# Kernel tuning notes

Hardware: AMD Instinct MI355X
Metric: run time of the kernel (lower is better)

## Reference

```python
"""Two trunk layers of a hybrid diffusion / flow-matching backbone, one inference step.

Group (i) context pass:  x_prompt (BATCH, SEQ, D_MODEL) -> y_prompt (BATCH, SEQ, D_MODEL).
Group (ii) denoising:    x_sample (DEC_BATCH, DEC_SEQ, D_MODEL) latent grid tokens, c (DEC_BATCH, D_MODEL),
                         cached per-layer context tensors for PAST_LEN context tokens -> y_sample.

Each layer: adaLN-modulated parallel head groups [2-D neighbourhood attention | bidirectional mLSTM |
GQA with per-head qk RMS-norm and 2-D axial rotary] reading one combined input projection and merged by one
output projection, then an expert-choice SwiGLU mixture of experts; post-LayerNorm with DeepNorm scaling.

Returned tuple (y_prompt, y_sample, new_na_k, new_na_v, new_gqa_k, new_gqa_v, new_mlstm_c, new_mlstm_n, new_mlstm_m):
  y_prompt     (BATCH, SEQ, D_MODEL)
  y_sample     (DEC_BATCH, DEC_SEQ, D_MODEL)
  new_na_k     (BATCH, DEPTH, SEQ, NA_HEADS, HEAD_DIM)       neighbourhood-attention context keys
  new_na_v     (BATCH, DEPTH, SEQ, NA_HEADS, HEAD_DIM)       neighbourhood-attention context values
  new_gqa_k    (BATCH, DEPTH, SEQ, GQA_KV_HEADS, HEAD_DIM)   GQA context keys (RMS-normalised, no rotary)
  new_gqa_v    (BATCH, DEPTH, SEQ, GQA_KV_HEADS, HEAD_DIM)
  new_mlstm_c  (BATCH, DEPTH, 2, ML_HEADS, HEAD_DIM, HEAD_DIM) final context matrix memory [fwd, bwd], axes [key, value]
  new_mlstm_n  (BATCH, DEPTH, 2, ML_HEADS, HEAD_DIM)         final context normaliser state
  new_mlstm_m  (BATCH, DEPTH, 2, ML_HEADS)                   final context running-max stabiliser
The cache_* / state_* inputs use the same layouts with leading dim DEC_BATCH and PAST_LEN context tokens.
"""
import jax
import jax.numpy as jnp
from jax import lax

D_MODEL = 1024
BATCH = 16
SEQ = 256
DEPTH = 2
DEC_BATCH = 2
DEC_SEQ = 2048
PAST_LEN = 256

GRID_W = 64
HEAD_DIM = 64
NA_HEADS = 6
NA_WIN_ROWS = 8
NA_WIN_COLS = 16
ML_HEADS = 4
ML_CHUNK = 64
GQA_HEADS = 6
GQA_KV_HEADS = 2
Q_BLOCK = 128
ROPE_THETA = 10000.0
N_EXPERTS = 16
EC_CAPACITY = 2
EXPERT_HIDDEN = 2816
NORM_EPS = 1e-6
NA_W = NA_HEADS * HEAD_DIM
ML_W = ML_HEADS * HEAD_DIM
GQA_W = GQA_HEADS * HEAD_DIM
GQA_KV_W = GQA_KV_HEADS * HEAD_DIM
MIX_W = NA_W + ML_W + GQA_W
N_GATES = 4 * ML_HEADS
PROJ_SIZES = (NA_W, NA_W, NA_W, ML_W, ML_W, ML_W, ML_W, N_GATES, GQA_W, GQA_KV_W, GQA_KV_W)
PROJ_W = 3 * NA_W + 4 * ML_W + N_GATES + GQA_W + 2 * GQA_KV_W
DEEPNORM_ALPHA = (2 * DEPTH) ** 0.25
DEEPNORM_BETA = (8 * DEPTH) ** -0.25
ATTN_SCALE = HEAD_DIM ** -0.5
F32 = jnp.float32


def layer_norm(x, g, b):
    xf = x.astype(F32)
    mu = jnp.mean(xf, -1, keepdims=True)
    var = jnp.mean(jnp.square(xf - mu), -1, keepdims=True)
    return ((xf - mu) * lax.rsqrt(var + NORM_EPS) * g + b).astype(x.dtype)


def rms_norm(x, g):
    xf = x.astype(F32)
    return (xf * lax.rsqrt(jnp.mean(xf * xf, -1, keepdims=True) + NORM_EPS) * g).astype(x.dtype)


def adaln_modulation(cond, ada_w, ada_b):
    m = jax.nn.silu(cond) @ ada_w + ada_b
    return jnp.split(m, 6, axis=-1)


def modulate(x, shift, scale):
    return x * (1.0 + scale[:, None, :]) + shift[:, None, :]


def heads(a):
    return a.reshape(*a.shape[:-1], a.shape[-1] // HEAD_DIM, HEAD_DIM)


def split_projection(z):
    parts, start = [], 0
    for size in PROJ_SIZES:
        parts.append(z[..., start:start + size])
        start += size
    return parts


def axial_rope(n_tokens):
    t = jnp.arange(n_tokens)
    row = (t // GRID_W).astype(F32)
    col = (t % GRID_W).astype(F32)
    half = HEAD_DIM // 2
    inv = ROPE_THETA ** (-jnp.arange(0, half, 2, dtype=F32) / half)
    ang_r = row[:, None] * inv
    ang_c = col[:, None] * inv
    ang = jnp.concatenate([ang_r, ang_r, ang_c, ang_c], -1)
    return jnp.cos(ang), jnp.sin(ang)


def rotate_half(x):
    x1, x2 = jnp.split(x, 2, -1)
    return jnp.concatenate([-x2, x1], -1)


def apply_axial_rope(x, cos, sin):
    xf = x.astype(F32)
    xr, xc = jnp.split(xf, 2, -1)
    rot = jnp.concatenate([rotate_half(xr), rotate_half(xc)], -1)
    return (xf * cos[:, None, :] + rot * sin[:, None, :]).astype(x.dtype)


def dense_attention(q, k, v):
    B, S, Hq, d = q.shape
    Hk = k.shape[2]
    qg = q.reshape(B, S, Hk, Hq // Hk, d)
    s = jnp.einsum('bqhgd,bkhd->bhgqk', qg, k).astype(F32) * ATTN_SCALE
    p = jax.nn.softmax(s, -1).astype(v.dtype)
    o = jnp.einsum('bhgqk,bkhd->bqhgd', p, v)
    return o.reshape(B, S, Hq * d)


def neighbourhood_attention(q, k, v, rpb, ctx_k, ctx_v):
    B, L, H, d = q.shape
    rows = L // GRID_W
    kr = min(NA_WIN_ROWS, rows)
    kc = NA_WIN_COLS
    r = jnp.arange(rows)
    row_start = jnp.clip(r - kr // 2, 0, rows - kr)
    row_idx = row_start[:, None] + jnp.arange(kr)
    cq = jnp.arange(GRID_W)
    col_start = jnp.clip(cq - kc // 2, 0, GRID_W - kc)
    ck = jnp.arange(GRID_W)
    in_win = (ck[None, :] >= col_start[:, None]) & (ck[None, :] < col_start[:, None] + kc)
    dr = row_idx - r[:, None]
    dc = jnp.clip(ck[None, :] - cq[:, None], -(kc - 1), kc - 1)
    bias = rpb[:, dr[:, None, :, None] + NA_WIN_ROWS - 1, dc[None, :, None, :] + NA_WIN_COLS - 1]
    bias = jnp.transpose(bias, (1, 2, 0, 3, 4)).astype(F32)
    qg = q.reshape(B, rows, GRID_W, H, d)
    kg = k.reshape(B, rows, GRID_W, H, d)[:, row_idx]
    vg = v.reshape(B, rows, GRID_W, H, d)[:, row_idx]
    s_loc = jnp.einsum('brwhd,brjkhd->brwhjk', qg, kg).astype(F32) * ATTN_SCALE + bias[None]
    s_loc = jnp.where(in_win[None, None, :, None, None, :], s_loc, -jnp.inf)
    s_ctx = jnp.einsum('brwhd,bphd->brwhp', qg, ctx_k).astype(F32) * ATTN_SCALE
    n_loc = kr * GRID_W
    s = jnp.concatenate([s_loc.reshape(B, rows, GRID_W, H, n_loc), s_ctx], -1)
    p = jax.nn.softmax(s, -1).astype(v.dtype)
    p_loc = p[..., :n_loc].reshape(B, rows, GRID_W, H, kr, GRID_W)
    p_ctx = p[..., n_loc:]
    o = jnp.einsum('brwhjk,brjkhd->brwhd', p_loc, vg) + jnp.einsum('brwhp,bphd->brwhd', p_ctx, ctx_v)
    return o.reshape(B, L, H * d)


def gqa_latent(q, k, v, ctx_k, ctx_v):
    B, L, Hq, d = q.shape
    Hk = k.shape[2]
    keys = jnp.concatenate([ctx_k, k], 1)
    vals = jnp.concatenate([ctx_v, v], 1)
    qb = q.reshape(B, L // Q_BLOCK, Q_BLOCK, Hk, Hq // Hk, d).transpose(1, 0, 2, 3, 4, 5)

    def block(qi):
        s = jnp.einsum('bqhgd,bkhd->bhgqk', qi, keys).astype(F32) * ATTN_SCALE
        p = jax.nn.softmax(s, -1).astype(vals.dtype)
        return jnp.einsum('bhgqk,bkhd->bqhgd', p, vals)

    o = lax.map(block, qb)
    return o.transpose(1, 0, 2, 3, 4, 5).reshape(B, L, Hq * d)


def mlstm_chunked(q, k, v, log_i, log_f, c0, n0, m0):
    B, H, L, d = q.shape
    T = ML_CHUNK
    nc = L // T

    def to_chunks(a):
        return jnp.moveaxis(a.reshape(B, H, nc, T, *a.shape[3:]), 2, 0)

    xs = tuple(to_chunks(a) for a in (q, k, v, log_i, log_f))
    causal = jnp.tril(jnp.ones((T, T), bool))

    def step(carry, inp):
        c, n, m = carry
        qc, kc, vc, ic, fc = inp
        b = jnp.cumsum(fc, -1)
        dmat = b[..., :, None] - b[..., None, :] + ic[..., None, :]
        dmat = jnp.where(causal, dmat, -jnp.inf)
        m_inter = b + m[..., None]
        m_j = jnp.maximum(m_inter, jnp.max(dmat, -1))
        w = jnp.exp(dmat - m_j[..., None])
        decay = jnp.exp(m_inter - m_j)
        qk = jnp.einsum('bhjd,bhsd->bhjs', qc, kc) * w
        num = decay[..., None] * jnp.einsum('bhjk,bhkv->bhjv', qc, c) + jnp.einsum('bhjs,bhsv->bhjv', qk, vc)
        den = decay * jnp.einsum('bhjk,bhk->bhj', qc, n) + jnp.sum(qk, -1)
        h = num / jnp.maximum(jnp.abs(den), jnp.exp(-m_j))[..., None]
        b_last = b[..., -1]
        g = b_last[..., None] - b + ic
        m_new = jnp.maximum(b_last + m, jnp.max(g, -1))
        ws = jnp.exp(g - m_new[..., None])
        d_last = jnp.exp(b_last + m - m_new)
        c_new = d_last[..., None, None] * c + jnp.einsum('bhs,bhsk,bhsv->bhkv', ws, kc, vc)
        n_new = d_last[..., None] * n + jnp.einsum('bhs,bhsk->bhk', ws, kc)
        return (c_new, n_new, m_new), h

    (c, n, m), h = lax.scan(step, (c0, n0, m0), xs)
    h = jnp.moveaxis(h, 0, 2).reshape(B, H, L, d)
    return h, c, n, m


def mlstm_mix(ml, norm_g, c0, n0, m0):
    q, k, v, o, g = ml
    gi_f, gf_f, gi_b, gf_b = [jnp.swapaxes(a, 1, 2) for a in jnp.split(g.astype(F32), 4, -1)]
    c0, n0, m0 = c0.astype(F32), n0.astype(F32), m0.astype(F32)
    h_f, cf, nf, mf = mlstm_chunked(q, k, v, gi_f, jax.nn.log_sigmoid(gf_f), c0[:, 0], n0[:, 0], m0[:, 0])
    flip = lambda a: jnp.flip(a, 2)
    h_b, cb, nb, mb = mlstm_chunked(flip(q), flip(k), flip(v), flip(gi_b), jax.nn.log_sigmoid(flip(gf_b)),
                                    c0[:, 1], n0[:, 1], m0[:, 1])
    h = h_f + flip(h_b)
    mu = jnp.mean(h, -1, keepdims=True)
    var = jnp.mean(jnp.square(h - mu), -1, keepdims=True)
    h = (h - mu) * lax.rsqrt(var + NORM_EPS)
    B, H, L, d = h.shape
    h = jnp.swapaxes(h, 1, 2).reshape(B, L, H * d) * norm_g
    out = (h * jax.nn.sigmoid(o.astype(F32))).astype(o.dtype)
    return out, (jnp.stack([cf, cb], 1), jnp.stack([nf, nb], 1), jnp.stack([mf, mb], 1))


def mixer_inputs(h, w_in, b_gate, qk_norm_g):
    z = h @ w_in
    na_q, na_k, na_v, ml_q, ml_k, ml_v, ml_o, ml_g, gq_q, gq_k, gq_v = split_projection(z)
    to_bhld = lambda a: jnp.swapaxes(heads(a), 1, 2).astype(F32)
    na = (heads(na_q), heads(na_k), heads(na_v))
    ml = (to_bhld(ml_q), to_bhld(ml_k) * ATTN_SCALE, to_bhld(ml_v), ml_o, ml_g + b_gate)
    gq = (rms_norm(heads(gq_q), qk_norm_g[0]), rms_norm(heads(gq_k), qk_norm_g[1]), heads(gq_v))
    return na, ml, gq


def context_mixers(h, w_in, b_gate, qk_norm_g, ml_norm_g):
    na, ml, gq = mixer_inputs(h, w_in, b_gate, qk_norm_g)
    B = h.shape[0]
    zc = jnp.zeros((B, 2, ML_HEADS, HEAD_DIM, HEAD_DIM), F32)
    zn = jnp.zeros((B, 2, ML_HEADS, HEAD_DIM), F32)
    zm = jnp.zeros((B, 2, ML_HEADS), F32)
    out_a = dense_attention(*na)
    out_b, (sc, sn, sm) = mlstm_mix(ml, ml_norm_g, zc, zn, zm)
    out_c = dense_attention(*gq)
    mixed = jnp.concatenate([out_a, out_b, out_c], -1)
    return mixed, (na[1], na[2], gq[1], gq[2], sc, sn, sm)


def latent_mixers(h, w_in, b_gate, qk_norm_g, ml_norm_g, rpb, ck_a, cv_a, ck_c, cv_c, sc, sn, sm):
    na, ml, gq = mixer_inputs(h, w_in, b_gate, qk_norm_g)
    out_a = neighbourhood_attention(na[0], na[1], na[2], rpb, ck_a, cv_a)
    out_b, _ = mlstm_mix(ml, ml_norm_g, sc, sn, sm)
    cos, sin = axial_rope(h.shape[1])
    out_c = gqa_latent(apply_axial_rope(gq[0], cos, sin), apply_axial_rope(gq[1], cos, sin), gq[2], ck_c, cv_c)
    return jnp.concatenate([out_a, out_b, out_c], -1)


def expert_choice_ffn(x, router_w, w_gate, w_up, w_down):
    n = x.shape[0]
    cap = EC_CAPACITY * n // N_EXPERTS
    aff = jax.nn.softmax((x @ router_w).astype(F32), -1)
    g, idx = lax.top_k(aff.T, cap)
    xe = x[idx]
    hid = jax.nn.silu(jnp.einsum('ecd,edf->ecf', xe, w_gate)) * jnp.einsum('ecd,edf->ecf', xe, w_up)
    ye = jnp.einsum('ecf,efd->ecd', hid, w_down) * g[..., None].astype(x.dtype)
    return jnp.zeros_like(x).at[idx.reshape(-1)].add(ye.reshape(-1, x.shape[-1]))


def finish_layer(x, mixed, mods, w_out, ln_g, ln_b, router_w, w_gate, w_up, w_down):
    _, _, gate1, shift2, scale2, gate2 = mods
    x = layer_norm(DEEPNORM_ALPHA * x + gate1[:, None, :] * (mixed @ w_out), ln_g[0], ln_b[0])
    h = modulate(x, shift2, scale2)
    ffn = jax.vmap(expert_choice_ffn, in_axes=(0, None, None, None, None))(h, router_w, w_gate, w_up, w_down)
    return layer_norm(DEEPNORM_ALPHA * x + gate2[:, None, :] * ffn, ln_g[1], ln_b[1])


def setup_inputs(seed: int = 0) -> dict:
    key = jax.random.key(seed)
    ks = jax.random.split(key, 32)

    def nrm(i, shape, scale=1.0):
        return scale * jax.random.normal(ks[i], shape, F32)

    f_bias = jnp.linspace(3.0, 6.0, ML_HEADS, dtype=F32)
    b_gate = jnp.concatenate([nrm(13, (DEPTH, ML_HEADS), 0.1), f_bias + nrm(14, (DEPTH, ML_HEADS), 0.1),
                              nrm(15, (DEPTH, ML_HEADS), 0.1), f_bias + nrm(16, (DEPTH, ML_HEADS), 0.1)], -1)
    return {
        'x_prompt': nrm(0, (BATCH, SEQ, D_MODEL)),
        'x_sample': nrm(1, (DEC_BATCH, DEC_SEQ, D_MODEL)),
        'c': nrm(2, (DEC_BATCH, D_MODEL)),
        'cache_na_k': nrm(3, (DEC_BATCH, DEPTH, PAST_LEN, NA_HEADS, HEAD_DIM)),
        'cache_na_v': nrm(4, (DEC_BATCH, DEPTH, PAST_LEN, NA_HEADS, HEAD_DIM)),
        'cache_gqa_k': nrm(5, (DEC_BATCH, DEPTH, PAST_LEN, GQA_KV_HEADS, HEAD_DIM)),
        'cache_gqa_v': nrm(6, (DEC_BATCH, DEPTH, PAST_LEN, GQA_KV_HEADS, HEAD_DIM)),
        'state_mlstm_c': nrm(7, (DEC_BATCH, DEPTH, 2, ML_HEADS, HEAD_DIM, HEAD_DIM), 0.1),
        'state_mlstm_n': nrm(8, (DEC_BATCH, DEPTH, 2, ML_HEADS, HEAD_DIM), 0.1),
        'state_mlstm_m': nrm(9, (DEC_BATCH, DEPTH, 2, ML_HEADS)),
        'c_ctx': nrm(10, (D_MODEL,)),
        'ada_w': nrm(11, (DEPTH, D_MODEL, 6 * D_MODEL), 0.5 * D_MODEL ** -0.5),
        'ada_b': nrm(12, (DEPTH, 6 * D_MODEL), 0.02),
        'w_in': nrm(17, (DEPTH, D_MODEL, PROJ_W), D_MODEL ** -0.5),
        'b_gate': b_gate,
        'w_out': nrm(18, (DEPTH, MIX_W, D_MODEL), DEEPNORM_BETA * MIX_W ** -0.5),
        'na_rpb': nrm(19, (DEPTH, NA_HEADS, 2 * NA_WIN_ROWS - 1, 2 * NA_WIN_COLS - 1), 0.1),
        'qk_norm_g': 1.0 + nrm(20, (DEPTH, 2, HEAD_DIM), 0.1),
        'ml_norm_g': 1.0 + nrm(21, (DEPTH, ML_W), 0.1),
        'ln_g': 1.0 + nrm(22, (DEPTH, 2, D_MODEL), 0.1),
        'ln_b': nrm(23, (DEPTH, 2, D_MODEL), 0.02),
        'router_w': nrm(24, (DEPTH, D_MODEL, N_EXPERTS), D_MODEL ** -0.5),
        'w_gate': nrm(25, (DEPTH, N_EXPERTS, D_MODEL, EXPERT_HIDDEN), D_MODEL ** -0.5),
        'w_up': nrm(26, (DEPTH, N_EXPERTS, D_MODEL, EXPERT_HIDDEN), D_MODEL ** -0.5),
        'w_down': nrm(27, (DEPTH, N_EXPERTS, EXPERT_HIDDEN, D_MODEL), DEEPNORM_BETA * EXPERT_HIDDEN ** -0.5),
    }


def reference(x_prompt, x_sample, c, cache_na_k, cache_na_v, cache_gqa_k, cache_gqa_v,
              state_mlstm_c, state_mlstm_n, state_mlstm_m, c_ctx, ada_w, ada_b, w_in, b_gate,
              w_out, na_rpb, qk_norm_g, ml_norm_g, ln_g, ln_b, router_w, w_gate, w_up, w_down):
    xp = x_prompt
    collected = [[] for _ in range(7)]
    for l in range(DEPTH):
        mods = adaln_modulation(c_ctx[None, :], ada_w[l], ada_b[l])
        h = modulate(xp, mods[0], mods[1])
        mixed, ctx_tensors = context_mixers(h, w_in[l], b_gate[l], qk_norm_g[l], ml_norm_g[l])
        for lst, t in zip(collected, ctx_tensors):
            lst.append(t)
        xp = finish_layer(xp, mixed, mods, w_out[l], ln_g[l], ln_b[l], router_w[l], w_gate[l], w_up[l], w_down[l])
    y_prompt = xp
    new_na_k, new_na_v, new_gqa_k, new_gqa_v, new_mlstm_c, new_mlstm_n, new_mlstm_m = [
        jnp.stack(lst, 1).astype(x_prompt.dtype) for lst in collected]

    xs = x_sample
    for l in range(DEPTH):
        mods = adaln_modulation(c, ada_w[l], ada_b[l])
        h = modulate(xs, mods[0], mods[1])
        mixed = latent_mixers(h, w_in[l], b_gate[l], qk_norm_g[l], ml_norm_g[l], na_rpb[l],
                              cache_na_k[:, l], cache_na_v[:, l], cache_gqa_k[:, l], cache_gqa_v[:, l],
                              state_mlstm_c[:, l], state_mlstm_n[:, l], state_mlstm_m[:, l])
        xs = finish_layer(xs, mixed, mods, w_out[l], ln_g[l], ln_b[l], router_w[l], w_gate[l], w_up[l], w_down[l])
    y_sample = xs
    return (y_prompt, y_sample, new_na_k, new_na_v, new_gqa_k, new_gqa_v, new_mlstm_c, new_mlstm_n, new_mlstm_m)
```

## Files before the change

kernel.hip:

```cpp
#ifndef EMU
#include <hip/hip_runtime.h>
#define DEV __device__ __forceinline__
#else
#define DEV static inline __attribute__((always_inline))
#endif
#include <stdint.h>
#include <stddef.h>

#ifndef CFG_D
#define CFG_D 1024
#define CFG_BATCH 16
#define CFG_SEQ 256
#define CFG_DEC_BATCH 2
#define CFG_DEC_SEQ 2048
#define CFG_PAST 256
#define CFG_EH 2816
#endif
constexpr int D = CFG_D, BATCH = CFG_BATCH, SEQ = CFG_SEQ, DEC_BATCH = CFG_DEC_BATCH, DEC_SEQ = CFG_DEC_SEQ, PAST = CFG_PAST, EH = CFG_EH;
constexpr int DEPTH = 2, HD = 64, NAH = 6, MLH = 4, GQH = 6, GQKV = 2, NEXP = 16, GRIDW = 64;
constexpr int NP = BATCH * SEQ, NS = DEC_BATCH * DEC_SEQ, NT = NP + NS, NCOND = 1 + DEC_BATCH;
constexpr int PROJ_W = 2832, MIXW = 1024;
constexpr int CAP_P = SEQ / 8, CAP_S = DEC_SEQ / 8, SLOTS = BATCH * CAP_P + DEC_BATCH * CAP_S;
constexpr int ROWS = DEC_SEQ / GRIDW, KR = ROWS < 8 ? ROWS : 8, KC = 16;
constexpr int NCH_P = SEQ / 64, NCH_S = DEC_SEQ / 64;
constexpr float ALPHA = 1.41421356237309515f;
constexpr float ATT_SCALE = 0.125f;
constexpr float EPS = 1e-6f;
static_assert(SLOTS % 256 == 0 && NP % 256 == 0 && NS % 256 == 0 && SEQ % 256 == 0 && DEC_SEQ % 256 == 0, "tile divisibility");
static_assert(D % 256 == 0 && EH % 128 == 0 && PAST % 64 == 0, "tile divisibility");

typedef unsigned short bf16_t;
typedef short s8v __attribute__((ext_vector_type(8)));
typedef short s4v __attribute__((ext_vector_type(4)));
typedef float f16v __attribute__((ext_vector_type(16)));
typedef float f4v __attribute__((ext_vector_type(4)));
typedef unsigned u4v __attribute__((ext_vector_type(4)));
typedef unsigned u2v __attribute__((ext_vector_type(2)));

enum { I_XP = 0, I_XS, I_C, I_CNAK, I_CNAV, I_CGQK, I_CGQV, I_SC, I_SN, I_SM, I_CCTX, I_ADAW, I_ADAB, I_WIN, I_BGATE, I_WOUT, I_RPB, I_QKG, I_MLG,
       I_LNG, I_LNB, I_RW, I_WG, I_WU, I_WD, N_IN };

constexpr size_t O_YP = 0;
constexpr size_t O_YS = O_YP + (size_t)NP * D;
constexpr size_t O_NAK = O_YS + (size_t)NS * D;
constexpr size_t O_NAV = O_NAK + (size_t)BATCH * DEPTH * SEQ * NAH * HD;
constexpr size_t O_GQK = O_NAV + (size_t)BATCH * DEPTH * SEQ * NAH * HD;
constexpr size_t O_GQV = O_GQK + (size_t)BATCH * DEPTH * SEQ * GQKV * HD;
constexpr size_t O_MC = O_GQV + (size_t)BATCH * DEPTH * SEQ * GQKV * HD;
constexpr size_t O_MN = O_MC + (size_t)BATCH * DEPTH * 2 * MLH * HD * HD;
constexpr size_t O_MM = O_MN + (size_t)BATCH * DEPTH * 2 * MLH * HD;
constexpr size_t O_END = O_MM + (size_t)BATCH * DEPTH * 2 * MLH;

constexpr size_t al256(size_t x) { return (x + 255) & ~(size_t)255; }
constexpr size_t WS_BAR = 0;
constexpr size_t WS_BAR_BYTES = 32768;
constexpr size_t WS_MODS = WS_BAR + WS_BAR_BYTES;
constexpr size_t WS_ROPE = al256(WS_MODS + (size_t)DEPTH * NCOND * 6 * D * 4);
constexpr size_t WS_CNAK = al256(WS_ROPE + 64 * 16 * 2 * 4);
constexpr size_t WS_CNAV = al256(WS_CNAK + (size_t)DEC_BATCH * DEPTH * PAST * NAH * HD * 2);
constexpr size_t WS_CGQK = al256(WS_CNAV + (size_t)DEC_BATCH * DEPTH * PAST * NAH * HD * 2);
constexpr size_t WS_CGQV = al256(WS_CGQK + (size_t)DEC_BATCH * DEPTH * PAST * GQKV * HD * 2);
constexpr size_t WS_XBUF = al256(WS_CGQV + (size_t)DEC_BATCH * DEPTH * PAST * GQKV * HD * 2);
constexpr size_t WS_HMOD = al256(WS_XBUF + (size_t)NT * D * 4);
constexpr size_t WS_GATES = al256(WS_HMOD + (size_t)NT * D * 2);
constexpr size_t WS_NAQ = al256(WS_GATES + (size_t)NT * 16 * 4);
constexpr size_t WS_NAK = al256(WS_NAQ + (size_t)NT * 384 * 2);
constexpr size_t WS_NAV = al256(WS_NAK + (size_t)NT * 384 * 2);
constexpr size_t WS_MLQ = al256(WS_NAV + (size_t)NT * 384 * 2);
constexpr size_t WS_MLK = al256(WS_MLQ + (size_t)NT * 256 * 2);
constexpr size_t WS_MLV = al256(WS_MLK + (size_t)NT * 256 * 2);
constexpr size_t WS_MLO = al256(WS_MLV + (size_t)NT * 256 * 2);
constexpr size_t WS_GQQ = al256(WS_MLO + (size_t)NT * 256 * 2);
constexpr size_t WS_GQK = al256(WS_GQQ + (size_t)NT * 384 * 2);
constexpr size_t WS_GQV = al256(WS_GQK + (size_t)NT * 128 * 2);
constexpr size_t WS_MIXED = al256(WS_GQV + (size_t)NT * 128 * 2);
constexpr size_t WS_U = al256(WS_MIXED + (size_t)NT * MIXW * 2);
constexpr size_t WS_X1 = al256(WS_U + (size_t)NT * D * 4);
constexpr size_t WS_H2 = al256(WS_X1 + (size_t)NT * D * 4);
constexpr size_t WS_AFF = al256(WS_H2 + (size_t)NT * D * 2);
constexpr size_t WS_IDX = al256(WS_AFF + (size_t)NT * 16 * 4);
constexpr size_t WS_GSEL = al256(WS_IDX + (size_t)NEXP * SLOTS * 4);
constexpr size_t WS_TOKSLOT = al256(WS_GSEL + (size_t)NEXP * SLOTS * 4);
constexpr size_t WS_HID = al256(WS_TOKSLOT + (size_t)NT * 16 * 4);
constexpr size_t WS_YE = al256(WS_HID + (size_t)NEXP * SLOTS * EH * 2);
constexpr int ML_NU = 2048, ML_AG = 2112;
constexpr int MLSUM_STRIDE = 2048 + 64 + 64;
constexpr int N_MLSUM = (BATCH * NCH_P + DEC_BATCH * NCH_S) * MLH * 2;
constexpr size_t WS_MLSUM = al256(WS_YE + (size_t)NEXP * SLOTS * D * 2);
constexpr int PART_STRIDE = 256 * 64 + 512;
constexpr int N_PART = DEC_BATCH * GQH * (DEC_SEQ / 256) * 2;
constexpr size_t WS_PART = al256(WS_MLSUM + (size_t)N_MLSUM * MLSUM_STRIDE * 4);
constexpr size_t WS_TOTAL = al256(WS_PART + (size_t)N_PART * PART_STRIDE * 4);

struct Params {
    const float* in[N_IN];
    float* out;
    char* ws;
    int ph0, ph1;
};

DEV float bf2f(bf16_t s) { unsigned u = ((unsigned)s) << 16; return __builtin_bit_cast(float, u); }
DEV bf16_t f2bf(float f) {
#ifdef EMU
    unsigned u = __builtin_bit_cast(unsigned, f); u += 0x7fffu + ((u >> 16) & 1u); return (bf16_t)(u >> 16);
#else
    return __builtin_bit_cast(bf16_t, (__bf16)f);
#endif
}
DEV unsigned pack2(float a, float b) {
#ifdef EMU
    return (unsigned)f2bf(a) | ((unsigned)f2bf(b) << 16);
#else
    typedef __bf16 b2 __attribute__((ext_vector_type(2))); b2 r; r[0] = (__bf16)a; r[1] = (__bf16)b; return __builtin_bit_cast(unsigned, r);
#endif
}
DEV float fexp(float x) {
#ifdef EMU
    return expf(x);
#else
    return __expf(x);
#endif
}
DEV float fexp2(float x) {
#ifdef EMU
    return exp2f(x);
#else
    return __builtin_amdgcn_exp2f(x);
#endif
}
DEV float frcp(float x) {
#ifdef EMU
    return 1.f / x;
#else
    return __builtin_amdgcn_rcpf(x);
#endif
}
DEV float sigmoidf_(float x) { return frcp(1.f + fexp(-x)); }
DEV float siluf_(float x) { return x * frcp(1.f + fexp(-x)); }
DEV float flog(float x) {
#ifdef EMU
    return logf(x);
#else
    return __logf(x);
#endif
}
DEV float frsqrt(float x) {
#ifdef EMU
    return 1.f / sqrtf(x);
#else
    return __builtin_amdgcn_rsqf(x);
#endif
}
DEV float logsigmoidf_(float x) { return fminf(x, 0.f) - flog(1.f + fexp(-fabsf(x))); }
DEV f16v mfma32(s8v a, s8v b, f16v c) {
#ifdef EMU
    return emu_mfma_32x32x16_bf16(a, b, c);
#else
    typedef __bf16 bf8 __attribute__((ext_vector_type(8)));
    return __builtin_amdgcn_mfma_f32_32x32x16_bf16(__builtin_bit_cast(bf8, a), __builtin_bit_cast(bf8, b), c, 0, 0, 0);
#endif
}
DEV s4v lds_tr16(const void* p) {
#ifdef EMU
    return emu_ds_read_tr16_b64(p);
#else
    typedef s4v __attribute__((address_space(3))) * lp;
    return __builtin_amdgcn_ds_read_tr16_b64_v4i16((lp)(p));
#endif
}
#ifdef EMU
DEV float wave_sum(float v) { for (int m = 32; m >= 1; m >>= 1) v += __shfl_xor(v, m); return v; }
#else
template <int CTRL, int RM> DEV float dpp_f(float v) { return __builtin_bit_cast(float, __builtin_amdgcn_update_dpp(0, __builtin_bit_cast(int, v), CTRL, RM, 0xF, false)); }
DEV float wave_sum(float v) {
    v += dpp_f<0xB1, 0xF>(v); v += dpp_f<0x4E, 0xF>(v); v += dpp_f<0x141, 0xF>(v); v += dpp_f<0x140, 0xF>(v);
    v += dpp_f<0x142, 0xA>(v); v += dpp_f<0x143, 0xC>(v);
    return __builtin_bit_cast(float, __builtin_amdgcn_readlane(__builtin_bit_cast(int, v), 63));
}
#endif
DEV float wave_max(float v) { for (int m = 32; m >= 1; m >>= 1) v = fmaxf(v, __shfl_xor(v, m)); return v; }
DEV f16v f16zero() { f16v z; for (int i = 0; i < 16; ++i) z[i] = 0.f; return z; }

#ifdef EMU
#define VGPR_PIN(x) do {} while (0)
#define SGPR_PIN(x) do {} while (0)
#define SCHED_FENCE() do {} while (0)
#define CFENCE() do {} while (0)
#else
#define SCHED_FENCE() __builtin_amdgcn_sched_barrier(0)
#define SGPR_PIN(x) asm volatile("" : "+s"(x))
#define VGPR_PIN(x) asm volatile("" : "+v"(x))
#define CFENCE() asm volatile("" ::: "memory")
#endif
#ifdef EMU
DEV int get_tid() { return (int)threadIdx.x; }
#else
DEV int get_tid() { int t = threadIdx.x; asm volatile("" : "+v"(t)); return t; }
#endif
struct UnitIter { int i, end, step; };
DEV UnitIter unit_iter(int NU) {
    const int G = (int)gridDim.x, b = (int)blockIdx.x;
    UnitIter it;
#ifndef XCD_MODE
#define XCD_MODE 0
#endif
    if ((G & 7) == 0 && (NU & 7) == 0) { const int W = G >> 3, x = XCD_MODE ? b / W : b & 7, j = XCD_MODE ? b % W : b >> 3, C = NU >> 3; it.i = x * C + j; it.end = (x + 1) * C; it.step = W; }
    else { it.i = b; it.end = NU; it.step = G; }
    return it;
}
DEV int tok_cond(int t) { return t < NP ? 0 : 1 + (t - NP) / DEC_SEQ; }

#ifndef EMU
#define XB_TMO      128
#define XB_XCNT(j)  (256  + 64 * (j))
#define XB_XSUB(j)  (1280 + 64 * (j))
#define XB_XGEN(j)  (2304 + 64 * (j))
#define XB_TOP      3328
#define XB_TOPGEN   3392
#define XCD_BAR_WORDS 3456
#define XB_SPIN_CAP (1u << 20)
#define LAS __attribute__((address_space(3)))
__device__ __forceinline__ unsigned xb_ld(unsigned* p)              { return __hip_atomic_load(p, __ATOMIC_RELAXED, __HIP_MEMORY_SCOPE_AGENT); }
__device__ __forceinline__ unsigned xb_add(unsigned* p, unsigned v) { return __hip_atomic_fetch_add(p, v, __ATOMIC_RELAXED, __HIP_MEMORY_SCOPE_AGENT); }
__device__ __forceinline__ unsigned xb_xcc_id() { return (unsigned)__builtin_amdgcn_s_getreg((3 << 11) | 20) & 0xFu; }
#define XB_SPIN(cond, bar) do { unsigned _sp = 0; while (cond) { __builtin_amdgcn_s_sleep(1); \
    if ((++_sp & 255u) == 0u) { if (xb_ld(&(bar)[XB_TMO])) break; if (_sp > XB_SPIN_CAP) { atomicAdd(&(bar)[XB_TMO], 1u); break; } } } } while (0)
struct XcdBarrier { unsigned* bar; unsigned x; volatile LAS unsigned* st; };
__device__ __forceinline__ XcdBarrier xcd_barrier_post(unsigned* bar, volatile LAS unsigned* st) {
    XcdBarrier b; b.bar = bar; b.x = xb_xcc_id(); b.st = st;
    if (threadIdx.x == 0) (void)xb_add(&bar[XB_XCNT(b.x)], 1u);
    return b;
}
__device__ __forceinline__ void xcd_barrier_complete(unsigned* bar, unsigned x, unsigned& nloc, unsigned& nx) {
    const unsigned G = gridDim.x * gridDim.y * gridDim.z;
    unsigned sum, cnt, mine, sp = 0u;
    for (;;) {
        sum = 0u; cnt = 0u; mine = 0u;
#pragma unroll
        for (unsigned j = 0; j < 16; ++j) { const unsigned c = xb_ld(&bar[XB_XCNT(j)]); sum += c; cnt += (c > 0u) ? 1u : 0u; mine = (j == x) ? c : mine; }
        if (sum == G) break;
        __builtin_amdgcn_s_sleep(1);
        if ((++sp & 255u) == 0u) { if (xb_ld(&bar[XB_TMO])) break; if (sp > XB_SPIN_CAP) { atomicAdd(&bar[XB_TMO], 1u); break; } }
    }
    nloc = mine > 0u ? mine : 1u; nx = cnt > 0u ? cnt : 1u;
}
__device__ __forceinline__ void xcd_barrier(const XcdBarrier& b) {
    asm volatile("s_waitcnt vmcnt(0)" ::: "memory");
    __syncthreads();
    if (threadIdx.x == 0) {
        unsigned* bar = b.bar;
        __builtin_amdgcn_s_waitcnt(0);
        unsigned nloc = b.st[0], nx = b.st[1];
        if (nloc == 0u) { xcd_barrier_complete(bar, b.x, nloc, nx); b.st[0] = nloc; b.st[1] = nx; }
        const unsigned old = xb_add(&bar[XB_XSUB(b.x)], 1u);
        const unsigned gen = old / nloc;
        if (old + 1u == (gen + 1u) * nloc) {
            __builtin_amdgcn_fence(__ATOMIC_RELEASE, "agent");
            asm volatile("s_waitcnt vmcnt(0)" ::: "memory");
            const unsigned og = xb_add(&bar[XB_TOP], 1u);
            const unsigned tg = og / nx;
            if (og + 1u == (tg + 1u) * nx) xb_add(&bar[XB_TOPGEN], 1u);
            else XB_SPIN(xb_ld(&bar[XB_TOPGEN]) == tg, bar);
            __builtin_amdgcn_fence(__ATOMIC_ACQUIRE, "agent");
            xb_add(&bar[XB_XGEN(b.x)], 1u);
            asm volatile("s_waitcnt vmcnt(0)" ::: "memory");
        } else {
            XB_SPIN(xb_ld(&bar[XB_XGEN(b.x)]) == gen, bar);
            __builtin_amdgcn_fence(__ATOMIC_ACQUIRE, "agent");
            asm volatile("s_waitcnt vmcnt(0)" ::: "memory");
        }
    }
    __syncthreads();
}
#endif
constexpr int QUEUE_WORD0 = 4096;

constexpr int LROW = 144;
constexpr int GEMM_AS = 256 * LROW;
constexpr int GEMM_BS = 64 * (256 * 2 + 64);
constexpr int SMEM_XB = 2 * GEMM_AS + 2 * GEMM_BS;
constexpr int SMEM_AUX = SMEM_XB + 64;
constexpr int SMEM_BYTES = SMEM_AUX + 2048;

#ifdef EMU
struct BufRsrc { const char* base; };
DEV BufRsrc make_rsrc(const void* p) { BufRsrc r; r.base = (const char*)p; return r; }
DEV float buf_load_f32(BufRsrc r, unsigned voff, unsigned soff) { return *(const float*)(r.base + voff + soff); }
DEV u4v buf_load_b128(BufRsrc r, unsigned voff, unsigned soff) { return *(const u4v*)(r.base + voff + soff); }
#else
typedef __amdgpu_buffer_rsrc_t BufRsrc;
DEV BufRsrc make_rsrc(const void* p) { return __builtin_amdgcn_make_buffer_rsrc((void*)p, 0, 0x7fffffff, 0x00020000); }
DEV float buf_load_f32(BufRsrc r, unsigned voff, unsigned soff) { return __builtin_bit_cast(float, __builtin_amdgcn_raw_buffer_load_b32(r, voff, soff, 0)); }
DEV u4v buf_load_b128(BufRsrc r, unsigned voff, unsigned soff) { return __builtin_amdgcn_raw_buffer_load_b128(r, voff, soff, 0); }
#endif
#ifdef EMU
#define WAVE_SYNC() do { (void)__shfl(0, 0); } while (0)
#else
#define WAVE_SYNC() asm volatile("s_waitcnt lgkmcnt(0)" ::: "memory")
#endif
DEV char* wave_stage_ptr(char* smem, int wave) { return smem + (wave < 4 ? GEMM_AS + wave * 9216 : 2 * GEMM_AS + GEMM_BS + (wave - 4) * 9216); }
DEV void stage64_write_bf16(char* stg, int tt, const f16v& v0, const f16v& v1, int l31, int h) {
    char* row = stg + (tt * 32 + l31) * LROW;
#pragma unroll
    for (int ft = 0; ft < 2; ++ft) {
        const f16v& v = ft ? v1 : v0;
#pragma unroll
        for (int g = 0; g < 4; ++g) { u2v pk; pk[0] = pack2(v[4 * g], v[4 * g + 1]); pk[1] = pack2(v[4 * g + 2], v[4 * g + 3]); *(u2v*)(row + (ft * 32 + 8 * g + 4 * h) * 2) = pk; }
    }
}
DEV void stage64_write4(char* stg, int row, int col, float a, float b, float c, float d) {
    u2v pk; pk[0] = pack2(a, b); pk[1] = pack2(c, d); *(u2v*)(stg + row * LROW + col * 2) = pk;
}
DEV void stage64_flush_bf16(const char* stg, bf16_t* dst0, size_t row_stride, int lane) {
    WAVE_SYNC();
#pragma unroll
    for (int i = 0; i < 8; ++i) { const int r = (lane >> 3) + 8 * i, c = lane & 7; const u4v v = *(const u4v*)(stg + r * LROW + c * 16); *(u4v*)(dst0 + (size_t)r * row_stride + c * 8) = v; }
    WAVE_SYNC();
}
template <int NTW, int VAR, class Epi>
DEV void gemm_tile(char* smem, BufRsrc ars, unsigned ao0, unsigned ao1, unsigned ao2, unsigned ao3,
                   BufRsrc brs, unsigned bvo, unsigned blds, unsigned ldb4, int K, Epi&& epi) {
    constexpr int BN = 64 * NTW, NLD = 2 * NTW, KSTEP = 64 / NLD, RSB = BN * 2 + 64;
    const int tid = get_tid(), lane = tid & 63, wave = tid >> 6, wm = wave & 3, wn = wave >> 2, h = lane >> 5, l31 = lane & 31;
    char* As = smem; char* Bs = smem + 2 * GEMM_AS;
    constexpr int BSZ = GEMM_BS;
    const int ar = tid >> 3, ac = tid & 7;
    u4v areg[2]; f4v b0[NLD], b1[NLD];
    if (VAR & 3) { for (int i = 0; i < 2; ++i) areg[i] = (u4v){1u, 2u, 3u, 4u}; for (int j = 0; j < NLD; ++j) { b0[j] = (f4v){1.f, 1.f, 1.f, 1.f}; b1[j] = (f4v){2.f, 2.f, 2.f, 2.f}; } }
    f16v acc[NTW][2];
#pragma unroll
    for (int i = 0; i < NTW; ++i) { acc[i][0] = f16zero(); acc[i][1] = f16zero(); }
    auto gloadA = [&](int k0, bool real, int half) {
        if (VAR & 2) return;
        const unsigned so = real ? k0 * 2 : 0u;
        areg[0] = buf_load_b128(ars, real ? (half ? ao2 : ao0) : 0u, so); areg[1] = buf_load_b128(ars, real ? (half ? ao3 : ao1) : 0u, so);
    };
    auto gloadB = [&](int k0, bool real, f4v (&br)[NLD]) {
        if (VAR & 1) return;
        const unsigned vo = real ? bvo : 0u; const int kk = real ? k0 : 0;
        unsigned so = (unsigned)kk * ldb4;
#pragma unroll
        for (int j = 0; j < NLD; ++j) { br[j] = __builtin_bit_cast(f4v, buf_load_b128(brs, vo, so)); so += KSTEP * ldb4; SGPR_PIN(so); }
    };
    auto gloadB1 = [&](int k0, bool real, f4v (&br)[NLD], int j) {
        if (VAR & 1) return;
        br[j] = __builtin_bit_cast(f4v, buf_load_b128(brs, real ? bvo : 0u, (unsigned)((real ? k0 : 0) + j * KSTEP) * ldb4));
    };
    auto lstoreA = [&](int buf, int half) {
        if (VAR & 16) return;
        char* ab = As + buf * GEMM_AS + (ar + half * 128) * LROW + ac * 16;
        *(u4v*)(ab) = areg[0]; *(u4v*)(ab + 64 * LROW) = areg[1];
    };
    auto lstoreB1 = [&](int buf, const f4v (&br)[NLD], int j) {
        if (VAR & 16) return;
        u2v v; v[0] = pack2(br[j][0], br[j][1]); v[1] = pack2(br[j][2], br[j][3]); *(u2v*)(Bs + buf * BSZ + blds + j * KSTEP * RSB) = v;
    };
    auto lstoreB = [&](int buf, const f4v (&br)[NLD]) {
        if (VAR & 16) return;
        char* bb = Bs + buf * BSZ + blds;
#pragma unroll
        for (int j = 0; j < NLD; ++j) { u2v v; v[0] = pack2(br[j][0], br[j][1]); v[1] = pack2(br[j][2], br[j][3]); *(u2v*)(bb + j * KSTEP * RSB) = v; }
    };
    const unsigned btr = (unsigned)(8 * h + ((lane & 15) >> 2)) * RSB + (unsigned)((((lane >> 4) & 1) * 16 + 4 * (lane & 3)) * 2) + (unsigned)(wn * NTW * 32) * 2;
    const unsigned atr = (unsigned)(wm * 64 + l31) * LROW + h * 16;
    auto rdw = [&](int buf, int s, int ft) -> s8v {
        if (VAR & 64) { s8v z; for (int q = 0; q < 8; ++q) z[q] = (short)(0x3f80 + ft); return z; }
        const char* bb = Bs + buf * BSZ + btr + s * 16 * RSB + ft * 64;
        const s4v lo = lds_tr16(bb), hi = lds_tr16(bb + 4 * RSB);
        s8v wf; wf[0] = lo[0]; wf[1] = lo[1]; wf[2] = lo[2]; wf[3] = lo[3]; wf[4] = hi[0]; wf[5] = hi[1]; wf[6] = hi[2]; wf[7] = hi[3];
        return wf;
    };
    auto compute2 = [&](int buf, int s0, auto&& hook) {
        if (VAR & 8) { for (int g = 0; g < 2 * NTW; ++g) hook(g); return; }
        const char* ab = As + buf * GEMM_AS + atr;
        s8v xa[2];
        if (VAR & 64) { for (int q = 0; q < 8; ++q) { xa[0][q] = 0x3f80; xa[1][q] = 0x3f80; } } else { xa[0] = *(const s8v*)(ab + s0 * 32); xa[1] = *(const s8v*)(ab + 32 * LROW + s0 * 32); }
        s8v wcur = rdw(buf, s0, 0);
#pragma unroll
        for (int g = 0; g < 2 * NTW; ++g) {
            const int ft = g % NTW;
            s8v wnext = wcur;
            if (g + 1 < 2 * NTW) wnext = rdw(buf, s0 + (g + 1) / NTW, (g + 1) % NTW);
            if (VAR & 4) { acc[ft][0][0] += __builtin_bit_cast(float, (int)wcur[0] | ((int)xa[0][1] << 16)); acc[ft][1][0] += __builtin_bit_cast(float, (int)wcur[1] | ((int)xa[1][1] << 16)); }
            else { acc[ft][0] = mfma32(wcur, xa[0], acc[ft][0]); acc[ft][1] = mfma32(wcur, xa[1], acc[ft][1]); }
            if (g == NTW - 1 && !(VAR & 64)) { xa[0] = *(const s8v*)(ab + (s0 + 1) * 32); xa[1] = *(const s8v*)(ab + 32 * LROW + (s0 + 1) * 32); }
            wcur = wnext;
            hook(g);
            SCHED_FENCE();
        }
    };
    auto nohook = [](int) {};
    const int nk = K / 64;
    if (NTW == 2) {
        u4v a0[4], a1[4];
        if (VAR & 3) { for (int i = 0; i < 4; ++i) { a0[i] = (u4v){1u, 2u, 3u, 4u}; a1[i] = (u4v){1u, 2u, 3u, 4u}; } }
        auto gA = [&](int k0, bool real, u4v (&ar4)[4]) {
            if (VAR & 2) return;
            const unsigned so = real ? k0 * 2 : 0u;
            ar4[0] = buf_load_b128(ars, real ? ao0 : 0u, so); ar4[1] = buf_load_b128(ars, real ? ao1 : 0u, so);
            ar4[2] = buf_load_b128(ars, real ? ao2 : 0u, so); ar4[3] = buf_load_b128(ars, real ? ao3 : 0u, so);
        };
        auto sA = [&](int buf, const u4v (&ar4)[4]) {
            if (VAR & 16) return;
            char* ab = As + buf * GEMM_AS + ar * LROW + ac * 16;
#pragma unroll
            for (int i = 0; i < 4; ++i) *(u4v*)(ab + i * 64 * LROW) = ar4[i];
        };
        auto gA1 = [&](int k0, bool real, u4v (&ar4)[4], int i) {
            if (VAR & 2) return;
            const unsigned ao = i == 0 ? ao0 : i == 1 ? ao1 : i == 2 ? ao2 : ao3;
            ar4[i] = buf_load_b128(ars, real ? ao : 0u, real ? k0 * 2 : 0u);
        };
        auto sA1 = [&](int buf, const u4v (&ar4)[4], int i) {
            if (VAR & 16) return;
            *(u4v*)(As + buf * GEMM_AS + (ar + i * 64) * LROW + ac * 16) = ar4[i];
        };
        gA(0, true, a0); gloadB(0, true, b0); gA(64, true, a1); gloadB(64, true, b1);
        sA(0, a0); lstoreB(0, b0);
        __syncthreads();
        for (int kt = 0; kt < nk; kt += 2) {
            const bool t2 = kt + 2 < nk;
            compute2(0, 0, [&](int g) { gA1((kt + 2) * 64, t2, a0, g); lstoreB1(1, b1, g); });
            compute2(0, 2, [&](int g) { gloadB1((kt + 2) * 64, t2, b0, g); sA1(1, a1, g); });
            __syncthreads();
            compute2(1, 0, [&](int g) { gA1((kt + 3) * 64, t2, a1, g); lstoreB1(0, b0, g); });
            compute2(1, 2, [&](int g) { gloadB1((kt + 3) * 64, t2, b1, g); sA1(0, a0, g); });
            __syncthreads();
        }
    } else {
    {
        u4v ah0[2], ah1[2];
        if (VAR & 3) { ah0[0] = ah0[1] = ah1[0] = ah1[1] = (u4v){1u, 2u, 3u, 4u}; }
        auto gAh = [&](u4v (&st)[2], int hsel, int i, int k0, bool real) {
            if (VAR & 2) return;
            const unsigned ao = hsel ? (i ? ao3 : ao2) : (i ? ao1 : ao0);
            st[i] = buf_load_b128(ars, real ? ao : 0u, real ? k0 * 2 : 0u);
        };
        auto sAh = [&](int buf, const u4v (&st)[2], int hsel, int i) {
            if (VAR & 16) return;
            *(u4v*)(As + buf * GEMM_AS + (ar + hsel * 128 + i * 64) * LROW + ac * 16) = st[i];
        };
        gAh(ah0, 0, 0, 0, true); gAh(ah0, 0, 1, 0, true); gAh(ah1, 1, 0, 0, true); gAh(ah1, 1, 1, 0, true);
        gloadB(0, true, b0); gloadB(64, true, b1);
        sAh(0, ah0, 0, 0); sAh(0, ah0, 0, 1); sAh(0, ah1, 1, 0); sAh(0, ah1, 1, 1);
        lstoreB(0, b0);
        gAh(ah0, 0, 0, 64, true); gAh(ah0, 0, 1, 64, true);
        __syncthreads();
        for (int kt = 0; kt < nk; kt += 2) {
            const bool t2 = kt + 2 < nk;
            compute2(0, 0, [&](int g) {
                if (g & 1) gloadB1((kt + 2) * 64, t2, b0, g >> 1); else lstoreB1(1, b1, g >> 1);
                if (g == 1) gAh(ah1, 1, 0, (kt + 1) * 64, true); if (g == 3) gAh(ah1, 1, 1, (kt + 1) * 64, true);
                if (g == 4) sAh(1, ah0, 0, 0); if (g == 6) sAh(1, ah0, 0, 1); });
            compute2(0, 2, [&](int g) {
                if (g & 1) gloadB1((kt + 2) * 64, t2, b0, 4 + (g >> 1)); else lstoreB1(1, b1, 4 + (g >> 1));
                if (g == 1) gAh(ah0, 0, 0, (kt + 2) * 64, t2); if (g == 3) gAh(ah0, 0, 1, (kt + 2) * 64, t2);
                if (g == 4) sAh(1, ah1, 1, 0); if (g == 6) sAh(1, ah1, 1, 1); });
            __syncthreads();
            compute2(1, 0, [&](int g) {
                if (g & 1) gloadB1((kt + 3) * 64, t2, b1, g >> 1); else lstoreB1(0, b0, g >> 1);
                if (g == 1) gAh(ah1, 1, 0, (kt + 2) * 64, t2); if (g == 3) gAh(ah1, 1, 1, (kt + 2) * 64, t2);
                if (g == 4) sAh(0, ah0, 0, 0); if (g == 6) sAh(0, ah0, 0, 1); });
            compute2(1, 2, [&](int g) {
                if (g & 1) gloadB1((kt + 3) * 64, t2, b1, 4 + (g >> 1)); else lstoreB1(0, b0, 4 + (g >> 1));
                if (g == 1) gAh(ah0, 0, 0, (kt + 3) * 64, t2); if (g == 3) gAh(ah0, 0, 1, (kt + 3) * 64, t2);
                if (g == 4) sAh(0, ah1, 1, 0); if (g == 6) sAh(0, ah1, 1, 1); });
            __syncthreads();
        }
    }
    }
    if (VAR & 32) { float t = 0.f; for (int i = 0; i < NTW; ++i) t += acc[i][0][0] + acc[i][1][5]; if (t == 123.456f) *(float*)smem = t; }
    else epi(acc);
}

DEV void phase_ada(const Params& p, char* smem) {
    const int tid = get_tid();
    float* siluS = (float*)smem;
    float* red = (float*)(smem + NCOND * D * 4);
    for (int i = tid; i < NCOND * D; i += 512) {
        const int cnd = i / D, k = i % D;
        const float c = cnd == 0 ? p.in[I_CCTX][k] : p.in[I_C][(cnd - 1) * D + k];
        siluS[i] = c * frcp(1.f + fexp(-c));
    }
    __syncthreads();
    constexpr int CPL = 6 * D / 32, NCHUNK = DEPTH * CPL, KG = D / 16;
    float* mods = (float*)(p.ws + WS_MODS);
    const int col = tid & 31, kg = tid >> 5;
    for (int u = blockIdx.x; u < NCHUNK; u += gridDim.x) {
        const int l = u / CPL, c0 = (u % CPL) * 32;
        const float* W = p.in[I_ADAW] + (size_t)l * D * 6 * D + c0 + col;
        float acc[NCOND];
#pragma unroll
        for (int c = 0; c < NCOND; ++c) acc[c] = 0.f;
#pragma unroll 8
        for (int k = kg * KG; k < kg * KG + KG; ++k) {
            const float w = W[(size_t)k * 6 * D];
#pragma unroll
            for (int c = 0; c < NCOND; ++c) acc[c] += siluS[c * D + k] * w;
        }
#pragma unroll
        for (int c = 0; c < NCOND; ++c) red[(kg * NCOND + c) * 32 + col] = acc[c];
        __syncthreads();
        if (tid < 32 * NCOND) {
            const int c = tid >> 5, cc = tid & 31;
            float s = 0.f;
            for (int g = 0; g < 16; ++g) s += red[(g * NCOND + c) * 32 + cc];
            mods[((size_t)l * NCOND + c) * 6 * D + c0 + cc] = s + p.in[I_ADAB][(size_t)l * 6 * D + c0 + cc];
        }
        __syncthreads();
    }
    const int gtid = blockIdx.x * 512 + tid, gsz = gridDim.x * 512;
    float* rope = (float*)(p.ws + WS_ROPE);
    for (int i = gtid; i < 64 * 16; i += gsz) {
        const int pos = i >> 4, fi = i & 15;
        const float inv = fexp2(-(float)(2 * fi) * (13.287712379549449f / 32.f));
        const float ang = (float)pos * inv;
#ifdef EMU
        rope[2 * i] = cosf(ang); rope[2 * i + 1] = sinf(ang);
#else
        rope[2 * i] = __cosf(ang); rope[2 * i + 1] = __sinf(ang);
#endif
    }
    constexpr int NNA = DEC_BATCH * DEPTH * PAST * NAH * HD, NGQ = DEC_BATCH * DEPTH * PAST * GQKV * HD;
    bf16_t* cnak = (bf16_t*)(p.ws + WS_CNAK); bf16_t* cnav = (bf16_t*)(p.ws + WS_CNAV);
    bf16_t* cgqk = (bf16_t*)(p.ws + WS_CGQK); bf16_t* cgqv = (bf16_t*)(p.ws + WS_CGQV);
    for (int i = gtid; i < NNA; i += gsz) { cnak[i] = f2bf(p.in[I_CNAK][i]); cnav[i] = f2bf(p.in[I_CNAV][i]); }
    for (int i = gtid; i < NGQ; i += gsz) { cgqk[i] = f2bf(p.in[I_CGQK][i]); cgqv[i] = f2bf(p.in[I_CGQV][i]); }
}

constexpr int EPL = D / 64;
constexpr int W16ROW = 20;
template <int MODE>
DEV void phase_rows(const Params& p, char* smem, int l) {
    const int tid = get_tid(), lane = tid & 63, wave = tid >> 6;
    float* W16 = (float*)smem;
    const bool need_w = (MODE == 1) || (l < DEPTH);
    if (need_w) {
        for (int i = tid; i < D * 4; i += 512) {
            const int k = i >> 2, q = i & 3;
            const float* src = (MODE == 1) ? p.in[I_RW] + ((size_t)l * D + k) * 16 + q * 4 : p.in[I_WIN] + ((size_t)l * D + k) * PROJ_W + 2176 + q * 4;
            *(f4v*)(W16 + k * W16ROW + q * 4) = *(const f4v*)src;
        }
    }
    __syncthreads();
    const float* mods = (const float*)(p.ws + WS_MODS);
    auto load_row = [&](int t, float (&vr)[EPL], int& ms) {
        const float* rp = (MODE == 1) ? (const float*)(p.ws + WS_U) + (size_t)t * D
                        : (l == 0) ? (t < NP ? p.in[I_XP] + (size_t)t * D : p.in[I_XS] + (size_t)(t - NP) * D) : (const float*)(p.ws + WS_X1) + (size_t)t * D;
#pragma unroll
        for (int j = 0; j < EPL; ++j) vr[j] = rp[lane + 64 * j];
        if (MODE == 0 && l > 0) ms = lane < 16 ? ((const int*)(p.ws + WS_TOKSLOT))[(size_t)t * 16 + lane] : -1;
    };
    const int tstride = gridDim.x * 8;
    float vr[EPL]; int ms = -1;
    {
        const int t0 = blockIdx.x * 8 + wave;
        if (t0 < NT) load_row(t0, vr, ms);
    }
    for (int t = blockIdx.x * 8 + wave; t < NT; t += tstride) {
        const int cnd = tok_cond(t);
        float vn[EPL]; int msn = -1;
#pragma unroll
        for (int j = 0; j < EPL; ++j) vn[j] = 0.f;
        if (t + tstride < NT) load_row(t + tstride, vn, msn);
        float v[EPL];
        if (MODE == 0 && l > 0) {
            const float* g2 = mods + ((size_t)(l - 1) * NCOND + cnd) * 6 * D + 5 * D;
            float f[EPL], gv[EPL];
#pragma unroll
            for (int j = 0; j < EPL; ++j) { f[j] = 0.f; gv[j] = g2[lane + 64 * j]; }
            const int myslot = ms;
            unsigned vm = (unsigned)__ballot(myslot >= 0);
            while (vm) {
                const int e = __builtin_ctz(vm); vm &= vm - 1u;
                const int slot = __shfl(myslot, e);
                const bf16_t* yr = (const bf16_t*)(p.ws + WS_YE) + ((size_t)e * SLOTS + slot) * D;
#pragma unroll
                for (int j = 0; j < EPL; ++j) f[j] += bf2f(yr[lane + 64 * j]);
            }
#pragma unroll
            for (int j = 0; j < EPL; ++j) v[j] = ALPHA * vr[j] + gv[j] * f[j];
        } else {
#pragma unroll
            for (int j = 0; j < EPL; ++j) v[j] = vr[j];
        }
#pragma unroll
        for (int j = 0; j < EPL; ++j) vr[j] = vn[j];
        ms = msn;
        if (!(MODE == 0 && l == 0)) {
            const int li = (MODE == 0) ? (l - 1) * 2 + 1 : l * 2;
            const float* lg = p.in[I_LNG] + (size_t)li * D; const float* lb = p.in[I_LNB] + (size_t)li * D;
            float g[EPL], bb[EPL];
#pragma unroll
            for (int j = 0; j < EPL; ++j) { g[j] = lg[lane + 64 * j]; bb[j] = lb[lane + 64 * j]; }
            float s = 0.f;
#pragma unroll
            for (int j = 0; j < EPL; ++j) s += v[j];
            const float mu = wave_sum(s) * (1.f / D);
            float q = 0.f;
#pragma unroll
            for (int j = 0; j < EPL; ++j) { const float dlt = v[j] - mu; q += dlt * dlt; }
            const float rstd = frsqrt(wave_sum(q) * (1.f / D) + EPS);
            float* dst = (MODE == 1) ? (float*)(p.ws + WS_X1) + (size_t)t * D
                       : (l == DEPTH) ? (t < NP ? p.out + O_YP + (size_t)t * D : p.out + O_YS + (size_t)(t - NP) * D) : (float*)(p.ws + WS_XBUF) + (size_t)t * D;
#pragma unroll
            for (int j = 0; j < EPL; ++j) { v[j] = (v[j] - mu) * rstd * g[j] + bb[j]; dst[lane + 64 * j] = v[j]; }
        }
        if (MODE == 1 || l < DEPTH) {
            const float* sh = mods + ((size_t)l * NCOND + cnd) * 6 * D + (MODE == 1 ? 3 * D : 0); const float* sc = sh + D;
            bf16_t* hb = (bf16_t*)(p.ws + (MODE == 1 ? WS_H2 : WS_HMOD)) + (size_t)t * D;
            {
                float s1[EPL], s0[EPL];
#pragma unroll
                for (int j = 0; j < EPL; ++j) { s1[j] = sc[lane + 64 * j]; s0[j] = sh[lane + 64 * j]; }
#pragma unroll
                for (int j = 0; j < EPL; ++j) { v[j] = v[j] * (1.f + s1[j]) + s0[j]; hb[lane + 64 * j] = f2bf(v[j]); }
            }
            CFENCE();
            float a16[16];
#pragma unroll
            for (int e = 0; e < 16; ++e) a16[e] = 0.f;
#pragma unroll
            for (int j = 0; j < EPL; ++j) {
                const float hv = v[j];
                const float* wr = W16 + (lane + 64 * j) * W16ROW;
#pragma unroll
                for (int q = 0; q < 4; ++q) { const f4v w4 = *(const f4v*)(wr + 4 * q); a16[4 * q] += hv * w4[0]; a16[4 * q + 1] += hv * w4[1]; a16[4 * q + 2] += hv * w4[2]; a16[4 * q + 3] += hv * w4[3]; }
                if (j & 1) CFENCE();
            }
            float mine = -1e30f;
#pragma unroll
            for (int e = 0; e < 16; ++e) { const float sm = wave_sum(a16[e]); if (lane == e) mine = sm; }
            if (MODE == 0) {
                if (lane < 16) ((float*)(p.ws + WS_GATES))[(size_t)t * 16 + lane] = mine + p.in[I_BGATE][l * 16 + lane];
            } else {
                float mx = mine;
                for (int m = 8; m >= 1; m >>= 1) mx = fmaxf(mx, __shfl_xor(mx, m));
                const float ex = lane < 16 ? fexp(mine - mx) : 0.f;
                float sm = ex;
                for (int m = 8; m >= 1; m >>= 1) sm += __shfl_xor(sm, m);
                if (lane < 16) ((float*)(p.ws + WS_AFF))[(size_t)t * 16 + lane] = ex / sm;
            }
        }
    }
}

template <int NPL>
DEV void topk_wave(const Params& p, int tb, int cap, int sbase, int e, int lane) {
    const float* aff = (const float*)(p.ws + WS_AFF);
    int* idx = (int*)(p.ws + WS_IDX); float* gsel = (float*)(p.ws + WS_GSEL); int* tokslot = (int*)(p.ws + WS_TOKSLOT);
    unsigned bits[NPL];
#pragma unroll
    for (int i = 0; i < NPL; ++i) bits[i] = __builtin_bit_cast(unsigned, aff[(size_t)(tb + lane + 64 * i) * 16 + e]);
    unsigned T = 0u;
    for (int b = 30; b >= 0; --b) {
        const unsigned cand = T | (1u << b);
        int cnt = 0;
#pragma unroll
        for (int i = 0; i < NPL; ++i) cnt += __popcll(__ballot(bits[i] >= cand));
        if (cnt >= cap) T = cand;
    }
    int ngt = 0;
#pragma unroll
    for (int i = 0; i < NPL; ++i) ngt += __popcll(__ballot(bits[i] > T));
    int need_eq = cap - ngt, run = 0;
    const unsigned long long lt = (1ull << lane) - 1ull;
#pragma unroll
    for (int i = 0; i < NPL; ++i) {
        const bool eq = bits[i] == T;
        const unsigned long long meq = __ballot(eq);
        const int eqrank = __popcll(meq & lt);
        const bool sel = bits[i] > T || (eq && eqrank < need_eq);
        const unsigned long long ms = __ballot(sel);
        const int t = tb + lane + 64 * i;
        if (sel) { const int slot = sbase + run + __popcll(ms & lt); idx[e * SLOTS + slot] = t; gsel[e * SLOTS + slot] = __builtin_bit_cast(float, bits[i]); tokslot[(size_t)t * 16 + e] = slot; }
        else tokslot[(size_t)t * 16 + e] = -1;
        run += __popcll(ms);
        const int neq = __popcll(meq); need_eq -= neq < need_eq ? neq : need_eq;
    }
}
template <int NPW>
DEV void topk_quad(const Params& p, char* smem, bool valid, int tb, int cap, int sbase, int e, int grp, int wq, int lane) {
    const float* aff = (const float*)(p.ws + WS_AFF);
    int* idx = (int*)(p.ws + WS_IDX); float* gsel = (float*)(p.ws + WS_GSEL); int* tokslot = (int*)(p.ws + WS_TOKSLOT);
    int* cntS = (int*)smem + grp * 64;
    const int t0 = tb + wq * (NPW * 64);
    unsigned bits[NPW];
#pragma unroll
    for (int i = 0; i < NPW; ++i) bits[i] = valid ? __builtin_bit_cast(unsigned, aff[(size_t)(t0 + lane + 64 * i) * 16 + e]) : 0u;
    unsigned T = 0u;
    for (int b = 30; b >= 0; --b) {
        const unsigned cand = T | (1u << b);
        int cnt = 0;
#pragma unroll
        for (int i = 0; i < NPW; ++i) cnt += __popcll(__ballot(bits[i] >= cand));
        if (lane == 0) cntS[(b & 1) * 4 + wq] = cnt;
        __syncthreads();
        const int tot = cntS[(b & 1) * 4] + cntS[(b & 1) * 4 + 1] + cntS[(b & 1) * 4 + 2] + cntS[(b & 1) * 4 + 3];
        if (tot >= cap) T = cand;
    }
    int ngt = 0, neqw = 0;
#pragma unroll
    for (int i = 0; i < NPW; ++i) { ngt += __popcll(__ballot(bits[i] > T)); neqw += __popcll(__ballot(bits[i] == T)); }
    if (lane == 0) { cntS[16 + wq] = ngt; cntS[20 + wq] = neqw; }
    __syncthreads();
    int gt_tot = 0;
    for (int w = 0; w < 4; ++w) gt_tot += cntS[16 + w];
    int rem = cap - gt_tot, run = 0, need_eq = 0;
    for (int w = 0; w < 4; ++w) {
        const int take = cntS[20 + w] < rem ? cntS[20 + w] : rem;
        if (w < wq) run += cntS[16 + w] + take;
        if (w == wq) need_eq = take;
        rem -= take;
    }
    if (!valid) return;
    const unsigned long long lt = (1ull << lane) - 1ull;
#pragma unroll
    for (int i = 0; i < NPW; ++i) {
        const bool eq = bits[i] == T;
        const unsigned long long meq = __ballot(eq);
        const int eqrank = __popcll(meq & lt);
        const bool sel = bits[i] > T || (eq && eqrank < need_eq);
        const unsigned long long ms = __ballot(sel);
        const int t = t0 + lane + 64 * i;
        if (sel) { const int slot = sbase + run + __popcll(ms & lt); idx[e * SLOTS + slot] = t; gsel[e * SLOTS + slot] = __builtin_bit_cast(float, bits[i]); tokslot[(size_t)t * 16 + e] = slot; }
        else tokslot[(size_t)t * 16 + e] = -1;
        run += __popcll(ms);
        const int neq = __popcll(meq); need_eq -= neq < need_eq ? neq : need_eq;
    }
}
DEV void phase_topk(const Params& p, char* smem) {
    const int tid = get_tid(), lane = tid & 63, wave = tid >> 6;
    constexpr int US = DEC_BATCH * NEXP, UP = BATCH * NEXP, NSB = (US + 1) / 2;
    static_assert(DEC_SEQ % 256 == 0, "quarter split");
    for (int ub = blockIdx.x; ub < NSB; ub += gridDim.x) {
        const int u = 2 * ub + (wave >> 2);
        const bool valid = u < US;
        const int b = valid ? u / NEXP : 0, e = valid ? u % NEXP : 0;
        topk_quad<DEC_SEQ / 256>(p, smem, valid, NP + b * DEC_SEQ, CAP_S, BATCH * CAP_P + b * CAP_S, e, wave >> 2, wave & 3, lane);
        __syncthreads();
    }
    const int gw = (gridDim.x - 1 - blockIdx.x) + gridDim.x * wave, nw = gridDim.x * 8;
    for (int u = gw; u < UP; u += nw) { const int b = u / NEXP, e = u % NEXP; topk_wave<SEQ / 64>(p, b * SEQ, CAP_P, b * CAP_P, e, lane); }
}

DEV void store_head_f32(float* dst_f32, const f16v& v0, const f16v& v1, int h) {
#pragma unroll
    for (int ft = 0; ft < 2; ++ft) {
        const f16v& v = ft ? v1 : v0;
#pragma unroll
        for (int g = 0; g < 4; ++g) { f4v o; o[0] = v[4 * g]; o[1] = v[4 * g + 1]; o[2] = v[4 * g + 2]; o[3] = v[4 * g + 3]; *(f4v*)(dst_f32 + ft * 32 + 8 * g + 4 * h) = o; }
    }
}
DEV void inproj_head(const Params& p, char* stg, const float* rope, int l, int t0, int cb, const f16v& a00, const f16v& a10, const f16v& a01, const f16v& a11, int lane) {
    const int l31 = lane & 31, h = lane >> 5;
    const bool isP = t0 < NP;
    bf16_t* dstb; size_t dstride;
    int f32out = 0, fhead = 0, fheads = 0; size_t fbase = 0;
    int mode = 0;
    if (cb < 1152) {
        const int seg = cb / 384, head = (cb % 384) / 64;
        dstb = (bf16_t*)(p.ws + (seg == 0 ? WS_NAQ : seg == 1 ? WS_NAK : WS_NAV)) + (size_t)t0 * 384 + head * 64; dstride = 384;
        if (seg >= 1 && isP) { f32out = 1; fbase = seg == 1 ? O_NAK : O_NAV; fhead = head; fheads = NAH; }
    } else if (cb < 2176) {
        const int seg = (cb - 1152) / 256, head = ((cb - 1152) % 256) / 64;
        dstb = (bf16_t*)(p.ws + (seg == 0 ? WS_MLQ : seg == 1 ? WS_MLK : seg == 2 ? WS_MLV : WS_MLO)) + (size_t)t0 * 256 + head * 64; dstride = 256;
        mode = seg == 1 ? 1 : 0;
    } else {
        const int c2 = cb - 2192;
        if (c2 < 384) { dstb = (bf16_t*)(p.ws + WS_GQQ) + (size_t)t0 * 384 + (c2 / 64) * 64; dstride = 384; mode = 2; }
        else if (c2 < 512) { const int head = (c2 - 384) / 64; dstb = (bf16_t*)(p.ws + WS_GQK) + (size_t)t0 * 128 + head * 64; dstride = 128; mode = 3;
                             if (isP) { f32out = 1; fbase = O_GQK; fhead = head; fheads = GQKV; } }
        else { const int head = (c2 - 512) / 64; dstb = (bf16_t*)(p.ws + WS_GQV) + (size_t)t0 * 128 + head * 64; dstride = 128;
               if (isP) { f32out = 1; fbase = O_GQV; fhead = head; fheads = GQKV; } }
    }
#pragma unroll
    for (int tt = 0; tt < 2; ++tt) {
        const int t = t0 + tt * 32 + l31;
        f16v v0 = tt ? a01 : a00, v1 = tt ? a11 : a10;
        if (mode == 1) { v0 *= ATT_SCALE; v1 *= ATT_SCALE; }
        if (mode >= 2) {
            float ss = 0.f;
#pragma unroll
            for (int r = 0; r < 16; ++r) ss += v0[r] * v0[r] + v1[r] * v1[r];
            ss += __shfl_xor(ss, 32);
            const float rn = frsqrt(ss * (1.f / 64.f) + EPS);
            const float* gq = p.in[I_QKG] + ((size_t)l * 2 + (mode == 2 ? 0 : 1)) * 64;
#pragma unroll
            for (int r = 0; r < 16; ++r) {
                const int d = (r & 3) + 8 * (r >> 2) + 4 * h;
                v0[r] *= rn * gq[d]; v1[r] *= rn * gq[32 + d];
            }
        }
        if (f32out) { const int bP = t / SEQ, sP = t % SEQ; store_head_f32(p.out + fbase + ((((size_t)bP * DEPTH + l) * SEQ + sP) * fheads + fhead) * 64, v0, v1, h); }
        if (mode >= 2 && !isP) {
            const int pos = (t - NP) % DEC_SEQ, prow = pos / GRIDW, pcol = pos % GRIDW;
#pragma unroll
            for (int rr = 0; rr < 8; ++rr) {
                const int fi = (rr & 3) + 8 * ((rr >> 2) & 1) + 4 * h;
                const float c0 = rope[(prow * 16 + fi) * 2], s0 = rope[(prow * 16 + fi) * 2 + 1];
                const float c1 = rope[(pcol * 16 + fi) * 2], s1 = rope[(pcol * 16 + fi) * 2 + 1];
                const float a_lo = v0[rr], a_hi = v0[rr + 8]; v0[rr] = a_lo * c0 - a_hi * s0; v0[rr + 8] = a_hi * c0 + a_lo * s0;
                const float b_lo = v1[rr], b_hi = v1[rr + 8]; v1[rr] = b_lo * c1 - b_hi * s1; v1[rr + 8] = b_hi * c1 + b_lo * s1;
            }
        }
        stage64_write_bf16(stg, tt, v0, v1, l31, h);
    }
    stage64_flush_bf16(stg, dstb, dstride, lane);
}
template <int VAR>
DEV void phase_inproj(const Params& p, char* smem, int l) {
    constexpr int NJ4 = 11, NMB = NT / 256, RPX = (NMB % 8 == 0) ? NMB / 8 : NMB, TPC = RPX * NJ4;
#ifdef IP_FORCE_FULL
    constexpr int FT = IP_FORCE_FULL;
#else
    constexpr int FT = (NMB % 8 == 0 && TPC > 32) ? 32 : 0;
#endif
    constexpr int UPC = FT + 2 * (TPC - FT), NCHUNK = (NMB % 8 == 0) ? 8 : 1;
    const int tid = get_tid(), lane = tid & 63, wave = tid >> 6, wm = wave & 3, wn = wave >> 2;
    const bf16_t* hmod = (const bf16_t*)(p.ws + WS_HMOD);
    const float* rope = (const float*)(p.ws + WS_ROPE);
    const bool chunked = (gridDim.x & 7) == 0 && NCHUNK == 8;
    const UnitIter it = unit_iter(NCHUNK * UPC);
    for (int uu = it.i; uu < it.end; uu += it.step) {
        const int x = uu / UPC, v = uu % UPC;
        const int tl = v < FT ? v : FT + ((v - FT) >> 1), half = v < FT ? -1 : ((v - FT) & 1);
        const int mb = x * RPX + tl % RPX, j4 = tl / RPX;
        (void)chunked;
        const unsigned ao = ((unsigned)(mb * 256 + (tid >> 3)) * D + (tid & 7) * 8) * 2;
        if (half < 0) {
            const int colbase = 256 * j4;
            const int zc = colbase + 4 * (tid & 63);
            const unsigned bvo = (unsigned)(zc < 2176 ? zc : zc + 16) * 4 + (unsigned)(tid >> 6) * (PROJ_W * 4);
            const unsigned blds = (unsigned)(tid >> 6) * 576u + (unsigned)(tid & 63) * 8u;
            gemm_tile<4, VAR>(smem, make_rsrc(hmod), ao, ao + 128u * D, ao + 256u * D, ao + 384u * D, make_rsrc(p.in[I_WIN] + (size_t)l * D * PROJ_W), bvo, blds, PROJ_W * 4, D, [&](f16v (&acc)[4][2]) {
                int lane_e = lane; VGPR_PIN(lane_e);
                char* stg = wave_stage_ptr(smem, wave);
#pragma unroll
                for (int hh = 0; hh < 2; ++hh) {
                    const int fh = colbase + wn * 128 + hh * 64;
                    inproj_head(p, stg, rope, l, mb * 256 + wm * 64, fh < 2176 ? fh : fh + 16, acc[2 * hh][0], acc[2 * hh + 1][0], acc[2 * hh][1], acc[2 * hh + 1][1], lane_e);
                }
            });
        } else {
            const int j = 2 * j4 + half;
            const int colbase = j < 17 ? 128 * j : 2192 + 128 * (j - 17);
            const unsigned bvo = (unsigned)(colbase + 4 * (tid & 31)) * 4 + (unsigned)(tid >> 5) * (PROJ_W * 4);
            const unsigned blds = (unsigned)(tid >> 5) * 320u + (unsigned)(tid & 31) * 8u;
            gemm_tile<2, VAR>(smem, make_rsrc(hmod), ao, ao + 128u * D, ao + 256u * D, ao + 384u * D, make_rsrc(p.in[I_WIN] + (size_t)l * D * PROJ_W), bvo, blds, PROJ_W * 4, D, [&](f16v (&acc)[2][2]) {
                int lane_e = lane; VGPR_PIN(lane_e);
                inproj_head(p, wave_stage_ptr(smem, wave), rope, l, mb * 256 + wm * 64, colbase + wn * 64, acc[0][0], acc[1][0], acc[0][1], acc[1][1], lane_e);
            });
        }
    }
}

template <int VAR>
DEV void phase_outproj(const Params& p, char* smem, int l) {
    constexpr int NC = D / 128, NU = (NT / 256) * NC;
    const int tid = get_tid(), lane = tid & 63, wave = tid >> 6, wm = wave & 3, wn = wave >> 2, h = lane >> 5, l31 = lane & 31;
    const bf16_t* mixed = (const bf16_t*)(p.ws + WS_MIXED);
    const float* mods = (const float*)(p.ws + WS_MODS);
    float* U = (float*)(p.ws + WS_U);
    constexpr int NMB = NT / 256, RPX = (NMB % 8 == 0) ? NMB / 8 : NMB;
    const UnitIter it = unit_iter(NU);
    for (int u = it.i; u < it.end; u += it.step) {
        const int mb = (u / (RPX * NC)) * RPX + u % RPX, cbk = (u / RPX) % NC;
        const unsigned ao = ((unsigned)(mb * 256 + (tid >> 3)) * MIXW + (tid & 7) * 8) * 2;
        const unsigned bvo = (unsigned)(cbk * 128 + 4 * (tid & 31)) * 4 + (unsigned)(tid >> 5) * (D * 4);
        const unsigned blds = (unsigned)(tid >> 5) * 320u + (unsigned)(tid & 31) * 8u;
        gemm_tile<2, VAR>(smem, make_rsrc(mixed), ao, ao + 128u * MIXW, ao + 256u * MIXW, ao + 384u * MIXW, make_rsrc(p.in[I_WOUT] + (size_t)l * MIXW * D), bvo, blds, D * 4, MIXW, [&](f16v (&acc)[2][2]) {
            int lane_e = lane; VGPR_PIN(lane_e); const int lane = lane_e, l31 = lane_e & 31, h = lane_e >> 5; (void)l31; (void)h;
            char* stg = wave_stage_ptr(smem, wave);
            const int t0 = mb * 256 + wm * 64;
            const float* g1 = mods + ((size_t)l * NCOND + tok_cond(t0)) * 6 * D + 2 * D;
#pragma unroll
            for (int ft = 0; ft < 2; ++ft) {
#pragma unroll
                for (int tt = 0; tt < 2; ++tt)
#pragma unroll
                    for (int g = 0; g < 4; ++g) { f4v o; o[0] = acc[ft][tt][4 * g]; o[1] = acc[ft][tt][4 * g + 1]; o[2] = acc[ft][tt][4 * g + 2]; o[3] = acc[ft][tt][4 * g + 3];
                        *(f4v*)(stg + (tt * 32 + l31) * LROW + (8 * g + 4 * h) * 4) = o; }
                WAVE_SYNC();
                const int f0 = cbk * 128 + wn * 64 + ft * 32 + (lane & 7) * 4;
                const f4v gv = *(const f4v*)(g1 + f0);
#pragma unroll
                for (int i = 0; i < 8; ++i) {
                    const int r = (lane >> 3) + 8 * i, t = t0 + r;
                    const f4v a = *(const f4v*)(stg + r * LROW + (lane & 7) * 16);
                    const float* xr = (l == 0) ? (t < NP ? p.in[I_XP] + (size_t)t * D : p.in[I_XS] + (size_t)(t - NP) * D) : (const float*)(p.ws + WS_XBUF) + (size_t)t * D;
                    const f4v xv = *(const f4v*)(xr + f0);
                    f4v o;
#pragma unroll
                    for (int q = 0; q < 4; ++q) o[q] = ALPHA * xv[q] + gv[q] * a[q];
                    *(f4v*)(U + (size_t)t * D + f0) = o;
                }
                WAVE_SYNC();
            }
        });
    }
}

template <int VAR>
DEV void phase_gateup(const Params& p, char* smem, int l) {
    constexpr int NRB = SLOTS / 256, NCB = EH / 128, NU = NEXP * NCB * NRB;
    const int tid = get_tid(), lane = tid & 63, wave = tid >> 6, wm = wave & 3, wn = wave >> 2, h = lane >> 5, l31 = lane & 31;
    const bf16_t* h2 = (const bf16_t*)(p.ws + WS_H2);
    const int* idx = (const int*)(p.ws + WS_IDX);
    bf16_t* hid = (bf16_t*)(p.ws + WS_HID);
    constexpr int TPC = NU / 8;
#ifdef GU_FORCE_HALF
    constexpr int HT = GU_FORCE_HALF;
#else
    constexpr int HT = (NU % 8 == 0 && TPC % 32 == 16) ? 16 : 0;
#endif
    constexpr int UPC = TPC + HT;
    const bool chunked = (gridDim.x & 7) == 0 && (NU & 7) == 0;
    const UnitIter it = unit_iter(chunked ? 8 * UPC : NU);
    for (int uu = it.i; uu < it.end; uu += it.step) {
        int u = uu, half = -1;
        if (chunked) { const int x = uu / UPC, v = uu % UPC; if (v < TPC - HT) u = x * TPC + v; else { const int hv = v - (TPC - HT); u = x * TPC + (TPC - HT) + (hv >> 1); half = hv & 1; } }
        const int rb = u % NRB, cbk = (u / NRB) % NCB, e = u / (NRB * NCB);
        const int* ip = idx + e * SLOTS + rb * 256 + (tid >> 3);
        const unsigned a0 = ((unsigned)ip[0] * D + (tid & 7) * 8) * 2, a1 = ((unsigned)ip[64] * D + (tid & 7) * 8) * 2;
        const unsigned a2 = ((unsigned)ip[128] * D + (tid & 7) * 8) * 2, a3 = ((unsigned)ip[192] * D + (tid & 7) * 8) * 2;
#ifdef EMU
        const int bw = tid >> 6;
#else
        const int bw = __builtin_amdgcn_readfirstlane(tid >> 6);
#endif
        const int is_up = bw & 1;
        const float* wmat = (is_up ? p.in[I_WU] : p.in[I_WG]) + ((size_t)l * NEXP + e) * D * EH;
        if (half < 0) {
        const int bkr = 2 * (bw >> 1) + ((tid >> 5) & 1), hc = 4 * (tid & 31);
        const int ncol = (hc >> 6) * 128 + (2 * ((hc >> 5) & 1) + is_up) * 32 + (hc & 31);
        const unsigned bvo = (unsigned)(cbk * 128 + hc) * 4 + (unsigned)bkr * (EH * 4);
        const unsigned blds = (unsigned)bkr * 576u + (unsigned)ncol * 2u;
        gemm_tile<4, VAR>(smem, make_rsrc(h2), a0, a1, a2, a3, make_rsrc(wmat), bvo, blds, EH * 4, D, [&](f16v (&acc)[4][2]) {
            int lane_e = lane; VGPR_PIN(lane_e); const int lane = lane_e, l31 = lane_e & 31, h = lane_e >> 5; (void)l31; (void)h;
            char* stg = wave_stage_ptr(smem, wave);
#pragma unroll
            for (int tt = 0; tt < 2; ++tt)
#pragma unroll
                for (int pr = 0; pr < 2; ++pr)
#pragma unroll
                    for (int g = 0; g < 4; ++g) {
                        float o[4];
#pragma unroll
                        for (int q = 0; q < 4; ++q) o[q] = siluf_(acc[2 * pr][tt][4 * g + q]) * acc[2 * pr + 1][tt][4 * g + q];
                        stage64_write4(stg, tt * 32 + l31, pr * 32 + 8 * g + 4 * h, o[0], o[1], o[2], o[3]);
                    }
            stage64_flush_bf16(stg, hid + ((size_t)e * SLOTS + rb * 256 + wm * 64) * EH + cbk * 128 + wn * 64, EH, lane);
        });
        } else {
        const int bkr = 4 * (bw >> 1) + ((tid >> 4) & 3), hc = 4 * (tid & 15);
        const int ncol = (hc >> 5) * 64 + is_up * 32 + (hc & 31);
        const unsigned bvo = (unsigned)(cbk * 128 + half * 64 + hc) * 4 + (unsigned)bkr * (EH * 4);
        const unsigned blds = (unsigned)bkr * 320u + (unsigned)ncol * 2u;
        gemm_tile<2, VAR>(smem, make_rsrc(h2), a0, a1, a2, a3, make_rsrc(wmat), bvo, blds, EH * 4, D, [&](f16v (&acc)[2][2]) {
            int lane_e = lane; VGPR_PIN(lane_e); const int lane = lane_e, l31 = lane_e & 31, h = lane_e >> 5; (void)l31; (void)h;
            char* stg = wave_stage_ptr(smem, wave);
#pragma unroll
            for (int tt = 0; tt < 2; ++tt)
#pragma unroll
                for (int g = 0; g < 4; ++g) {
                    float o[4];
#pragma unroll
                    for (int q = 0; q < 4; ++q) o[q] = siluf_(acc[0][tt][4 * g + q]) * acc[1][tt][4 * g + q];
                    stage64_write4(stg, tt * 32 + l31, 8 * g + 4 * h, o[0], o[1], o[2], o[3]);
                }
            WAVE_SYNC();
            bf16_t* dst0 = hid + ((size_t)e * SLOTS + rb * 256 + wm * 64) * EH + cbk * 128 + half * 64 + wn * 32;
#pragma unroll
            for (int i = 0; i < 4; ++i) { const int r = (lane >> 2) + 16 * i, c = lane & 3; const u4v v = *(const u4v*)(stg + r * LROW + c * 16); *(u4v*)(dst0 + (size_t)r * EH + c * 8) = v; }
            WAVE_SYNC();
        });
        }
    }
}

template <int VAR>
DEV void phase_down(const Params& p, char* smem, int l) {
    constexpr int NRB = SLOTS / 256, NCB = D / 256, NU = NEXP * NCB * NRB;
    const int tid = get_tid(), lane = tid & 63, wave = tid >> 6, wm = wave & 3, wn = wave >> 2, h = lane >> 5, l31 = lane & 31;
    const bf16_t* hid = (const bf16_t*)(p.ws + WS_HID);
    const float* gsel = (const float*)(p.ws + WS_GSEL);
    bf16_t* ye = (bf16_t*)(p.ws + WS_YE);
    const UnitIter it = unit_iter(NU);
    for (int u = it.i; u < it.end; u += it.step) {
        const int rb = u % NRB, cbk = (u / NRB) % NCB, e = u / (NRB * NCB);
        const unsigned ao = ((unsigned)(rb * 256 + (tid >> 3)) * EH + (tid & 7) * 8) * 2;
        const unsigned bvo = (unsigned)(cbk * 256 + 4 * (tid & 63)) * 4 + (unsigned)(tid >> 6) * (D * 4);
        const unsigned blds = (unsigned)(tid >> 6) * 576u + (unsigned)(tid & 63) * 8u;
        gemm_tile<4, VAR>(smem, make_rsrc(hid + (size_t)e * SLOTS * EH), ao, ao + 128u * EH, ao + 256u * EH, ao + 384u * EH, make_rsrc(p.in[I_WD] + ((size_t)l * NEXP + e) * EH * D), bvo, blds, D * 4, EH, [&](f16v (&acc)[4][2]) {
            int lane_e = lane; VGPR_PIN(lane_e); const int lane = lane_e, l31 = lane_e & 31, h = lane_e >> 5; (void)l31; (void)h;
            char* stg = wave_stage_ptr(smem, wave);
            const float gs0 = gsel[e * SLOTS + rb * 256 + wm * 64 + l31], gs1 = gsel[e * SLOTS + rb * 256 + wm * 64 + 32 + l31];
#pragma unroll
            for (int hb = 0; hb < 2; ++hb) {
#pragma unroll
                for (int tt = 0; tt < 2; ++tt) {
                    const float gs = tt ? gs1 : gs0;
#pragma unroll
                    for (int f2 = 0; f2 < 2; ++f2)
#pragma unroll
                        for (int g = 0; g < 4; ++g) { const f16v& a = acc[2 * hb + f2][tt]; stage64_write4(stg, tt * 32 + l31, f2 * 32 + 8 * g + 4 * h, a[4 * g] * gs, a[4 * g + 1] * gs, a[4 * g + 2] * gs, a[4 * g + 3] * gs); }
                }
                stage64_flush_bf16(stg, ye + ((size_t)e * SLOTS + rb * 256 + wm * 64) * D + cbk * 256 + wn * 128 + hb * 64, D, lane);
            }
        });
    }
}

struct AttnDesc {
    const bf16_t* q; int qstride;
    int ntiles, n0;
    const bf16_t *k0, *v0; int stride0;
    const bf16_t *k1, *v1; int stride1;
    int na;
    int r0, rlo;
    const float* rpb;
    bf16_t* out; int ostride;
    float* part;
};
constexpr int ATT_TILE = 64 * LROW;
DEV int na_row_start(int r) { int s = r - KR / 2; s = s < 0 ? 0 : s; return s > ROWS - KR ? ROWS - KR : s; }
DEV void attn_unit(char* smem, const AttnDesc& d) {
    const int tid = get_tid(), lane = tid & 63, wave = tid >> 6, h = lane >> 5, l31 = lane & 31;
    char* Ks = smem; char* Vs = smem + 2 * ATT_TILE; float* rpbS = (float*)(smem + 4 * ATT_TILE);
    if (d.na) { for (int i = tid; i < 15 * 31; i += 512) rpbS[i] = d.rpb[i] * 1.4426950408889634f; }
    const bf16_t* qp = d.q + (size_t)(wave * 32 + l31) * d.qstride + h * 8;
    s8v qf[4];
#pragma unroll
    for (int s = 0; s < 4; ++s) qf[s] = *(const s8v*)(qp + 16 * s);
    float m_run = -1e30f, l_run = 0.f;
    f16v o[2]; o[0] = f16zero(); o[1] = f16zero();
    const int srow = tid >> 3, sch = tid & 7;
    u4v kreg, vreg;
    auto gload = [&](int t) {
        const bf16_t *kp, *vp;
        if (t < d.n0) { const size_t off = (size_t)(t * 64 + srow) * d.stride0 + sch * 8; kp = d.k0 + off; vp = d.v0 + off; }
        else { const size_t off = (size_t)((t - d.n0) * 64 + srow) * d.stride1 + sch * 8; kp = d.k1 + off; vp = d.v1 + off; }
        kreg = *(const u4v*)kp; vreg = *(const u4v*)vp;
    };
    auto lstore = [&](int buf) { *(u4v*)(Ks + buf * ATT_TILE + srow * LROW + sch * 16) = kreg; *(u4v*)(Vs + buf * ATT_TILE + srow * LROW + sch * 16) = vreg; };
    const int qr = d.r0 + (wave >> 1), qw = (wave & 1) * 32 + l31;
    const int rs = na_row_start(qr);
    int cs = qw - KC / 2; cs = cs < 0 ? 0 : (cs > GRIDW - KC ? GRIDW - KC : cs);
    gload(0); lstore(0);
    __syncthreads();
    for (int t = 0; t < d.ntiles; ++t) {
        const int buf = t & 1;
        if (t + 1 < d.ntiles) gload(t + 1);
        const bool local = d.na && t >= d.n0;
        const int kr = d.rlo + (t - d.n0);
        const bool active = !local || (kr >= rs && kr < rs + KR);
        if (active) {
            const char* kb = Ks + buf * ATT_TILE + l31 * LROW + h * 16;
            f16v sa[2];
#pragma unroll
            for (int kt = 0; kt < 2; ++kt) {
                sa[kt] = f16zero();
#pragma unroll
                for (int s = 0; s < 4; ++s) { const s8v kf = *(const s8v*)(kb + kt * 32 * LROW + s * 32); sa[kt] = mfma32(kf, qf[s], sa[kt]); }
            }
            constexpr float C2 = ATT_SCALE * 1.4426950408889634f;
            float mx = -1e30f;
            if (local) {
#pragma unroll
                for (int kt = 0; kt < 2; ++kt)
#pragma unroll
                    for (int r = 0; r < 16; ++r) {
                        const int kc = kt * 32 + (r & 3) + 8 * (r >> 2) + 4 * h;
                        const bool inw = kc >= cs && kc < cs + KC;
                        const int bi = (kr - qr + 7) * 31 + (kc - qw + 15);
                        const float v = inw ? sa[kt][r] * C2 + rpbS[inw ? bi : 0] : -1e30f;
                        sa[kt][r] = v; mx = fmaxf(mx, v);
                    }
            } else {
#pragma unroll
                for (int kt = 0; kt < 2; ++kt)
#pragma unroll
                    for (int r = 0; r < 16; ++r) mx = fmaxf(mx, sa[kt][r]);
                mx *= C2;
            }
            mx = fmaxf(mx, __shfl_xor(mx, 32));
            if (__ballot(mx > m_run) != 0ull) {
                const float m_new = fmaxf(m_run, mx);
                const float alpha = fexp2(m_run - m_new);
                l_run *= alpha; m_run = m_new;
                o[0] *= alpha; o[1] *= alpha;
            }
            float ps = 0.f;
            if (local) {
#pragma unroll
                for (int kt = 0; kt < 2; ++kt)
#pragma unroll
                    for (int r = 0; r < 16; ++r) { const float pv = fexp2(sa[kt][r] - m_run); sa[kt][r] = pv; ps += pv; }
            } else {
#pragma unroll
                for (int kt = 0; kt < 2; ++kt)
#pragma unroll
                    for (int r = 0; r < 16; ++r) { const float pv = fexp2(sa[kt][r] * C2 - m_run); sa[kt][r] = pv; ps += pv; }
            }
            l_run += ps;
            const char* vb = Vs + buf * ATT_TILE + (4 * h + ((lane & 15) >> 2)) * LROW + (((lane >> 4) & 1) * 16 + 4 * (lane & 3)) * 2;
#pragma unroll
            for (int ks = 0; ks < 4; ++ks) {
                const int kt = ks >> 1, rb = 8 * (ks & 1);
                u4v pk; pk[0] = pack2(sa[kt][rb], sa[kt][rb + 1]); pk[1] = pack2(sa[kt][rb + 2], sa[kt][rb + 3]);
                pk[2] = pack2(sa[kt][rb + 4], sa[kt][rb + 5]); pk[3] = pack2(sa[kt][rb + 6], sa[kt][rb + 7]);
                const s8v pf = __builtin_bit_cast(s8v, pk);
                const char* vk = vb + (kt * 32 + 16 * (ks & 1)) * LROW;
#pragma unroll
                for (int dt = 0; dt < 2; ++dt) {
                    const s4v lo = lds_tr16(vk + dt * 64), hi = lds_tr16(vk + 8 * LROW + dt * 64);
                    s8v vf; vf[0] = lo[0]; vf[1] = lo[1]; vf[2] = lo[2]; vf[3] = lo[3]; vf[4] = hi[0]; vf[5] = hi[1]; vf[6] = hi[2]; vf[7] = hi[3];
                    o[dt] = mfma32(vf, pf, o[dt]);
                }
            }
        }
        if (t + 1 < d.ntiles) lstore(buf ^ 1);
        __syncthreads();
    }
    const float l_tot = l_run + __shfl_xor(l_run, 32);
    const int qrow = wave * 32 + l31;
    if (d.part) {
        float* po = d.part + (size_t)qrow * 64;
#pragma unroll
        for (int dt = 0; dt < 2; ++dt)
#pragma unroll
            for (int g = 0; g < 4; ++g) { f4v v; v[0] = o[dt][4 * g]; v[1] = o[dt][4 * g + 1]; v[2] = o[dt][4 * g + 2]; v[3] = o[dt][4 * g + 3]; *(f4v*)(po + dt * 32 + 8 * g + 4 * h) = v; }
        if (h == 0) { d.part[256 * 64 + qrow] = m_run; d.part[256 * 64 + 256 + qrow] = l_tot; }
    } else {
        const float inv = 1.f / l_tot;
        bf16_t* po = d.out + (size_t)qrow * d.ostride;
#pragma unroll
        for (int dt = 0; dt < 2; ++dt)
#pragma unroll
            for (int g = 0; g < 4; ++g) {
                u2v pk; pk[0] = pack2(o[dt][4 * g] * inv, o[dt][4 * g + 1] * inv); pk[1] = pack2(o[dt][4 * g + 2] * inv, o[dt][4 * g + 3] * inv);
                *(u2v*)(po + dt * 32 + 8 * g + 4 * h) = pk;
            }
    }
}

DEV int ml_sidx(int grp, int b, int head, int c) { return grp == 0 ? ((b * MLH + head) * NCH_P + c) : BATCH * MLH * NCH_P + ((b * MLH + head) * NCH_S + c); }
DEV float lane_prefix_sum(float v, int lane) { for (int dlt = 1; dlt < 64; dlt <<= 1) { const float o = __shfl(v, lane - dlt); if (lane >= dlt) v += o; } return v; }
DEV float lane_prefix_max(float v, int lane) { for (int dlt = 1; dlt < 64; dlt <<= 1) { const float o = __shfl(v, lane - dlt); if (lane >= dlt) v = fmaxf(v, o); } return v; }

DEV void mlstm_summary_unit(const Params& p, char* smem, int grp, int b, int head, int c) {
    const int tid = get_tid(), lane = tid & 63, wave = tid >> 6, h = lane >> 5, l31 = lane & 31;
    char* KT = smem;
    char* VT = smem + 2 * ATT_TILE;
    float* wsS = (float*)(smem + 3 * ATT_TILE);
    float* scal = wsS + 128;
    const int tb = (grp == 0 ? b * SEQ : NP + b * DEC_SEQ) + c * 64;
    const float* gates = (const float*)(p.ws + WS_GATES);
    if (wave == 0) {
        const float* gr = gates + (size_t)(tb + lane) * 16;
        const float i_f = gr[head], lf_f = logsigmoidf_(gr[4 + head]), i_b = gr[8 + head], lf_b = logsigmoidf_(gr[12 + head]);
        const float pf = lane_prefix_sum(lf_f, lane), pb = lane_prefix_sum(lf_b, lane);
        const float tot_f = __shfl(pf, 63), tot_b = __shfl(pb, 63);
        const float g_f = (tot_f - pf) + i_f, g_b = (pb - lf_b) + i_b;
        const float G_f = wave_max(g_f), G_b = wave_max(g_b);
        wsS[lane] = fexp(g_f - G_f); wsS[64 + lane] = fexp(g_b - G_b);
        if (lane == 0) { scal[0] = tot_f; scal[1] = tot_b; scal[2] = G_f; scal[3] = G_b; }
    }
    __syncthreads();
    {
        const int tau = tid >> 3, ch = tid & 7;
        const u4v kv = *(const u4v*)((const bf16_t*)(p.ws + WS_MLK) + (size_t)(tb + tau) * 256 + head * 64 + ch * 8);
        const u4v vv = *(const u4v*)((const bf16_t*)(p.ws + WS_MLV) + (size_t)(tb + tau) * 256 + head * 64 + ch * 8);
        const float wf = wsS[tau], wb = wsS[64 + tau];
#pragma unroll
        for (int j = 0; j < 8; ++j) {
            const bf16_t kb = (bf16_t)(kv[j >> 1] >> (16 * (j & 1))), vb = (bf16_t)(vv[j >> 1] >> (16 * (j & 1)));
            const int dim = ch * 8 + j; const float kf = bf2f(kb);
            *(bf16_t*)(KT + dim * LROW + tau * 2) = f2bf(kf * wf);
            *(bf16_t*)(KT + ATT_TILE + dim * LROW + tau * 2) = f2bf(kf * wb);
            *(bf16_t*)(VT + dim * LROW + tau * 2) = vb;
        }
    }
    __syncthreads();
    float* sum = (float*)(p.ws + WS_MLSUM);
    const int sidx = ml_sidx(grp, b, head, c);
    {
        const int dir = wave >> 2, mi = (wave >> 1) & 1, ni = wave & 1;
        f16v acc = f16zero();
#pragma unroll
        for (int s = 0; s < 4; ++s) {
            const s8v af = *(const s8v*)(KT + dir * ATT_TILE + (mi * 32 + l31) * LROW + (16 * s + 8 * h) * 2);
            const s8v bf = *(const s8v*)(VT + (ni * 32 + l31) * LROW + (16 * s + 8 * h) * 2);
            acc = mfma32(af, bf, acc);
        }
        bf16_t* U = (bf16_t*)(sum + (size_t)(sidx * 2 + dir) * MLSUM_STRIDE);
#pragma unroll
        for (int r = 0; r < 16; ++r) U[(mi * 32 + (r & 3) + 8 * (r >> 2) + 4 * h) * 64 + ni * 32 + l31] = f2bf(acc[r]);
    }
    if (tid < 128) {
        const int dir = tid >> 6, kd = tid & 63;
        float s = 0.f;
        for (int tau = 0; tau < 64; ++tau) s += bf2f(*(const bf16_t*)(KT + dir * ATT_TILE + kd * LROW + tau * 2));
        float* E = sum + (size_t)(sidx * 2 + dir) * MLSUM_STRIDE;
        E[ML_NU + kd] = s;
        if (kd == 0) { E[ML_AG] = scal[dir]; E[ML_AG + 1] = scal[2 + dir]; }
    }
    __syncthreads();
}

DEV void mlstm_output_unit(const Params& p, char* smem, int l, int grp, int b, int head, int c) {
    const int tid = get_tid(), lane = tid & 63, wave = tid >> 6, h = lane >> 5, l31 = lane & 31;
    const int nc = grp ? NCH_S : NCH_P;
    char* Qs = smem;
    char* Ks = smem + 2 * ATT_TILE;
    char* VT = smem + 4 * ATT_TILE;
    char* CT = smem + 6 * ATT_TILE;
    char* QK = smem + 8 * ATT_TILE;
    float* hS = (float*)(smem + 10 * ATT_TILE);
    float* vec = hS + 2 * 64 * 68;
    float* aS = vec; float* MjS = vec + 128; float* bS = vec + 256; float* nS = vec + 384; float* denp = vec + 512; float* qnS = vec + 768; float* scal = vec + 896;
    const int tb = (grp == 0 ? b * SEQ : NP + b * DEC_SEQ) + c * 64;
    const float* sum = (const float*)(p.ws + WS_MLSUM);
    const size_t qoff = (size_t)(tb + (tid >> 3)) * 256 + head * 64 + (tid & 7) * 8;
    const u4v q_r = *(const u4v*)((const bf16_t*)(p.ws + WS_MLQ) + qoff);
    const u4v k_r = *(const u4v*)((const bf16_t*)(p.ws + WS_MLK) + qoff);
    const u4v v_r = *(const u4v*)((const bf16_t*)(p.ws + WS_MLV) + qoff);
    const u4v o_r = *(const u4v*)((const bf16_t*)(p.ws + WS_MLO) + qoff);
    float g_i = 0.f, g_f = 0.f;
    if (wave < 2) { const float* gr = (const float*)(p.ws + WS_GATES) + (size_t)(tb + (wave ? 63 - lane : lane)) * 16; g_i = gr[wave * 8 + head]; g_f = gr[wave * 8 + 4 + head]; }
#pragma unroll
    for (int dir = 0; dir < 2; ++dir) {
        float C[8], nst = 0.f, m;
        if (grp == 0) {
#pragma unroll
            for (int i = 0; i < 8; ++i) C[i] = 0.f;
            m = 0.f;
        } else {
            const size_t sb = (((size_t)b * DEPTH + l) * 2 + dir) * MLH + head;
#pragma unroll
            for (int i = 0; i < 8; ++i) C[i] = p.in[I_SC][sb * 4096 + 8 * tid + i];
            if (tid < 64) nst = p.in[I_SN][sb * 64 + tid];
            m = p.in[I_SM][sb];
        }
        const int nsteps = dir == 0 ? c : nc - 1 - c;
        const bool fin = (grp == 0) && (dir == 0 ? c == nc - 1 : c == 0);
        {
            float A = 0.f, G = -1e30f;
            if (lane < nsteps) { const float* E = sum + (size_t)(ml_sidx(grp, b, head, dir == 0 ? lane : nc - 1 - lane) * 2 + dir) * MLSUM_STRIDE; A = E[ML_AG]; G = E[ML_AG + 1]; }
            const float P = lane_prefix_sum(A, lane);
            const float T = __shfl(P, 63);
            const float ev = lane < nsteps ? G + (T - P) : -1e30f;
            const float mc = fmaxf(m + T, wave_max(ev));
            const float coef = lane < nsteps ? fexp(ev - mc) : 0.f;
            const float coef0 = fexp(m + T - mc);
#pragma unroll
            for (int i = 0; i < 8; ++i) C[i] *= coef0;
            nst *= coef0;
#pragma unroll 4
            for (int st = 0; st < nsteps; ++st) {
                const float* E = sum + (size_t)(ml_sidx(grp, b, head, dir == 0 ? st : nc - 1 - st) * 2 + dir) * MLSUM_STRIDE;
                const float cf = __shfl(coef, st);
                const u4v uu = *(const u4v*)((const bf16_t*)E + 8 * tid);
#pragma unroll
                for (int i = 0; i < 8; ++i) C[i] += cf * bf2f((bf16_t)(uu[i >> 1] >> (16 * (i & 1))));
                if (tid < 64) nst += cf * E[ML_NU + tid];
            }
            m = mc;
        }
#pragma unroll
        for (int i = 0; i < 8; ++i) { const int e = 8 * tid + i; *(bf16_t*)(CT + dir * ATT_TILE + (e & 63) * LROW + (e >> 6) * 2) = f2bf(C[i]); }
        if (tid < 64) nS[dir * 64 + tid] = nst;
        if (tid == 0) scal[dir] = m;
        if (fin) {
            const float* E = sum + (size_t)(ml_sidx(grp, b, head, c) * 2 + dir) * MLSUM_STRIDE;
            const float A = E[ML_AG], G = E[ML_AG + 1];
            const float m_new = fmaxf(A + m, G);
            const float sc = fexp(A + m - m_new), su = fexp(G - m_new);
            const size_t ob = (((size_t)b * DEPTH + l) * 2 + dir) * MLH + head;
            const u4v uo = *(const u4v*)((const bf16_t*)E + 8 * tid);
#pragma unroll
            for (int i = 0; i < 8; ++i) p.out[O_MC + ob * 4096 + 8 * tid + i] = sc * C[i] + su * bf2f((bf16_t)(uo[i >> 1] >> (16 * (i & 1))));
            if (tid < 64) p.out[O_MN + ob * 64 + tid] = sc * nst + su * E[ML_NU + tid];
            if (tid == 0) p.out[O_MM + ob] = m_new;
        }
    }
    {
        const int row = tid >> 3, ch = tid & 7;
#pragma unroll
        for (int dir = 0; dir < 2; ++dir) {
            const int pr = dir ? 63 - row : row;
            *(u4v*)(Qs + dir * ATT_TILE + pr * LROW + ch * 16) = q_r;
            *(u4v*)(Ks + dir * ATT_TILE + pr * LROW + ch * 16) = k_r;
#pragma unroll
            for (int j = 0; j < 8; ++j) *(bf16_t*)(VT + dir * ATT_TILE + (ch * 8 + j) * LROW + pr * 2) = (bf16_t)(v_r[j >> 1] >> (16 * (j & 1)));
        }
    }
    __syncthreads();
    if (wave < 2) {
        const int dir = wave;
        const float ig = g_i, lf = logsigmoidf_(g_f);
        const float bj = lane_prefix_sum(lf, lane);
        const float a = ig - bj;
        const float Pj = lane_prefix_max(a, lane);
        aS[dir * 64 + lane] = a; bS[dir * 64 + lane] = bj; MjS[dir * 64 + lane] = fmaxf(scal[dir], Pj);
    } else if (wave < 4) {
        const int dir = wave - 2;
        float s = 0.f;
        for (int k = 0; k < 64; ++k) s += bf2f(*(const bf16_t*)(Qs + dir * ATT_TILE + lane * LROW + k * 2)) * nS[dir * 64 + k];
        qnS[dir * 64 + lane] = s;
    }
    __syncthreads();
    const int dir = wave >> 2, rt = (wave >> 1) & 1, jt = wave & 1;
    const int j = jt * 32 + l31;
    const float Mj = MjS[dir * 64 + j];
    {
        f16v acc = f16zero();
#pragma unroll
        for (int s4 = 0; s4 < 4; ++s4) {
            const s8v af = *(const s8v*)(Ks + dir * ATT_TILE + (rt * 32 + l31) * LROW + (16 * s4 + 8 * h) * 2);
            const s8v bf = *(const s8v*)(Qs + dir * ATT_TILE + j * LROW + (16 * s4 + 8 * h) * 2);
            acc = mfma32(af, bf, acc);
        }
        float dsum = 0.f;
#pragma unroll
        for (int g = 0; g < 4; ++g) {
            float o[4];
#pragma unroll
            for (int q = 0; q < 4; ++q) {
                const int s = rt * 32 + 8 * g + 4 * h + q;
                const float w = s <= j ? fexp(aS[dir * 64 + s] - Mj) : 0.f;
                o[q] = acc[4 * g + q] * w; dsum += o[q];
            }
            u2v pk; pk[0] = pack2(o[0], o[1]); pk[1] = pack2(o[2], o[3]);
            *(u2v*)(QK + dir * ATT_TILE + j * LROW + (rt * 32 + 8 * g + 4 * h) * 2) = pk;
        }
        dsum += __shfl_xor(dsum, 32);
        if (h == 0) denp[(dir * 2 + rt) * 64 + j] = dsum;
    }
    __syncthreads();
    {
        const float mst = scal[dir];
        const float decay = fexp(mst - Mj);
        f16v acc = f16zero();
#pragma unroll
        for (int s4 = 0; s4 < 4; ++s4) {
            const s8v af = *(const s8v*)(CT + dir * ATT_TILE + (rt * 32 + l31) * LROW + (16 * s4 + 8 * h) * 2);
            const s8v bf = *(const s8v*)(Qs + dir * ATT_TILE + j * LROW + (16 * s4 + 8 * h) * 2);
            acc = mfma32(af, bf, acc);
        }
        acc *= decay;
#pragma unroll
        for (int s4 = 0; s4 < 4; ++s4) {
            const s8v af = *(const s8v*)(VT + dir * ATT_TILE + (rt * 32 + l31) * LROW + (16 * s4 + 8 * h) * 2);
            const s8v bf = *(const s8v*)(QK + dir * ATT_TILE + j * LROW + (16 * s4 + 8 * h) * 2);
            acc = mfma32(af, bf, acc);
        }
        const float den = decay * qnS[dir * 64 + j] + denp[(dir * 2) * 64 + j] + denp[(dir * 2 + 1) * 64 + j];
        const float dn = fmaxf(fabsf(den), fexp(-(bS[dir * 64 + j] + Mj)));
        const float inv = 1.f / dn;
#pragma unroll
        for (int g = 0; g < 4; ++g) { f4v o; o[0] = acc[4 * g] * inv; o[1] = acc[4 * g + 1] * inv; o[2] = acc[4 * g + 2] * inv; o[3] = acc[4 * g + 3] * inv;
            *(f4v*)(hS + (dir * 64 + j) * 68 + rt * 32 + 8 * g + 4 * h) = o; }
    }
    __syncthreads();
    {
        const int tau = tid >> 3, v8 = (tid & 7) * 8;
        float hv[8]; float s = 0.f;
#pragma unroll
        for (int q = 0; q < 8; ++q) { hv[q] = hS[tau * 68 + v8 + q] + hS[(64 + 63 - tau) * 68 + v8 + q]; s += hv[q]; }
        s += __shfl_xor(s, 1); s += __shfl_xor(s, 2); s += __shfl_xor(s, 4);
        const float mu = s * (1.f / 64.f);
        float qq = 0.f;
#pragma unroll
        for (int q = 0; q < 8; ++q) { const float dlt = hv[q] - mu; qq += dlt * dlt; }
        qq += __shfl_xor(qq, 1); qq += __shfl_xor(qq, 2); qq += __shfl_xor(qq, 4);
        const float rstd = frsqrt(qq * (1.f / 64.f) + EPS);
        const int t = tb + tau;
        const u4v ov = o_r;
        const float* ng = p.in[I_MLG] + (size_t)l * 256 + head * 64 + v8;
        float o[8];
#pragma unroll
        for (int q = 0; q < 8; ++q) { const float og = bf2f((bf16_t)(ov[q >> 1] >> (16 * (q & 1)))); o[q] = (hv[q] - mu) * rstd * ng[q] * sigmoidf_(og); }
        u4v pk; pk[0] = pack2(o[0], o[1]); pk[1] = pack2(o[2], o[3]); pk[2] = pack2(o[4], o[5]); pk[3] = pack2(o[6], o[7]);
        *(u4v*)((bf16_t*)(p.ws + WS_MIXED) + (size_t)t * MIXW + 384 + head * 64 + v8) = pk;
    }
    __syncthreads();
}

DEV int queue_next(const Params& p, char* smem, int qi) {
    int* slot = (int*)(smem + SMEM_XB + 32);
    __syncthreads();
    if (threadIdx.x == 0) {
#ifdef EMU
        unsigned* w = (unsigned*)(p.ws + WS_BAR) + QUEUE_WORD0 + 64 * qi; *slot = (int)(*w)++;
#else
        *slot = (int)__hip_atomic_fetch_add((unsigned*)(p.ws + WS_BAR) + QUEUE_WORD0 + 64 * qi, 1u, __ATOMIC_RELAXED, __HIP_MEMORY_SCOPE_AGENT);
#endif
    }
    __syncthreads();
    return *slot;
}
DEV void phase_attn(const Params& p, char* smem, int l, int qi) {
    constexpr int QB_S = DEC_SEQ / 256, QB_P = SEQ / 256;
    constexpr int U_SG = DEC_BATCH * GQH * QB_S * 2, U_SN = DEC_BATCH * NAH * QB_S, U_PN = BATCH * NAH * QB_P, U_PG = BATCH * GQH * QB_P;
    constexpr int U_MP = BATCH * MLH * NCH_P, U_MS = DEC_BATCH * MLH * NCH_S;
    constexpr int NU = U_SG + U_SN + U_PN + U_PG + U_MP + U_MS;
    const bf16_t* naq = (const bf16_t*)(p.ws + WS_NAQ); const bf16_t* nak = (const bf16_t*)(p.ws + WS_NAK); const bf16_t* nav = (const bf16_t*)(p.ws + WS_NAV);
    const bf16_t* gqq = (const bf16_t*)(p.ws + WS_GQQ); const bf16_t* gqk = (const bf16_t*)(p.ws + WS_GQK); const bf16_t* gqv = (const bf16_t*)(p.ws + WS_GQV);
    bf16_t* mixed = (bf16_t*)(p.ws + WS_MIXED);
    for (;;) {
        int u = queue_next(p, smem, qi);
        if (u >= NU) break;
#ifdef PROBE_ATT
        if (qi >= 8) { const int cls = u < U_SG ? 1 : u < U_SG + U_SN ? 2 : u < U_SG + U_SN + U_PN + U_PG ? 3 : 4; if (cls != PROBE_ATT) continue; }
#endif
        AttnDesc d; d.na = 0; d.r0 = 0; d.rlo = 0; d.rpb = nullptr; d.part = nullptr; d.out = nullptr; d.ostride = MIXW; d.n0 = 0; d.k0 = d.v0 = nullptr; d.stride0 = 0;
        if (u < U_SG) {
            const int half = u & 1, qb = (u >> 1) % QB_S, qh = (u / (2 * QB_S)) % GQH, b = u / (2 * QB_S * GQH);
            const int kvh = qh / (GQH / GQKV);
            constexpr int NCT = PAST / 64, TT = NCT + DEC_SEQ / 64, H0 = TT / 2;
            const size_t tq = (size_t)NP + (size_t)b * DEC_SEQ + qb * 256;
            d.q = gqq + tq * 384 + qh * 64; d.qstride = 384;
            const bf16_t* lk = gqk + ((size_t)NP + (size_t)b * DEC_SEQ) * 128 + kvh * 64; const bf16_t* lv = gqv + ((size_t)NP + (size_t)b * DEC_SEQ) * 128 + kvh * 64;
            if (half == 0) {
                d.n0 = NCT; d.ntiles = H0; d.stride0 = 128;
                const size_t co = (((size_t)b * DEPTH + l) * PAST) * 128 + kvh * 64;
                d.k0 = (const bf16_t*)(p.ws + WS_CGQK) + co; d.v0 = (const bf16_t*)(p.ws + WS_CGQV) + co;
                d.k1 = lk; d.v1 = lv; d.stride1 = 128;
            } else {
                d.n0 = 0; d.ntiles = TT - H0; d.stride1 = 128;
                d.k1 = lk + (size_t)(H0 - NCT) * 64 * 128; d.v1 = lv + (size_t)(H0 - NCT) * 64 * 128;
            }
            d.part = (float*)(p.ws + WS_PART) + (size_t)u * PART_STRIDE;
        } else if (u < U_SG + U_SN) {
            const int uu = u - U_SG; const int qb = uu % QB_S, hd = (uu / QB_S) % NAH, b = uu / (QB_S * NAH);
            const size_t t0 = (size_t)NP + (size_t)b * DEC_SEQ;
            d.q = naq + (t0 + qb * 256) * 384 + hd * 64; d.qstride = 384;
            d.na = 1; d.r0 = qb * 4; d.rlo = na_row_start(d.r0);
            const int rhi = na_row_start(d.r0 + 3) + KR;
            d.n0 = PAST / 64; d.ntiles = d.n0 + (rhi - d.rlo); d.stride0 = 384; d.stride1 = 384;
            const size_t co = (((size_t)b * DEPTH + l) * PAST) * 384 + hd * 64;
            d.k0 = (const bf16_t*)(p.ws + WS_CNAK) + co; d.v0 = (const bf16_t*)(p.ws + WS_CNAV) + co;
            d.k1 = nak + (t0 + (size_t)d.rlo * 64) * 384 + hd * 64; d.v1 = nav + (t0 + (size_t)d.rlo * 64) * 384 + hd * 64;
            d.rpb = p.in[I_RPB] + ((size_t)l * NAH + hd) * 15 * 31;
            d.out = mixed + (t0 + qb * 256) * MIXW + hd * 64;
        } else if (u < U_SG + U_SN + U_PN) {
            const int uu = u - U_SG - U_SN; const int qb = uu % QB_P, hd = (uu / QB_P) % NAH, b = uu / (QB_P * NAH);
            const size_t t0 = (size_t)b * SEQ;
            d.q = naq + (t0 + qb * 256) * 384 + hd * 64; d.qstride = 384;
            d.n0 = 0; d.ntiles = SEQ / 64; d.stride1 = 384; d.k1 = nak + t0 * 384 + hd * 64; d.v1 = nav + t0 * 384 + hd * 64;
            d.out = mixed + (t0 + qb * 256) * MIXW + hd * 64;
        } else if (u < U_SG + U_SN + U_PN + U_PG) {
            const int uu = u - U_SG - U_SN - U_PN; const int qb = uu % QB_P, qh = (uu / QB_P) % GQH, b = uu / (QB_P * GQH);
            const int kvh = qh / (GQH / GQKV);
            const size_t t0 = (size_t)b * SEQ;
            d.q = gqq + (t0 + qb * 256) * 384 + qh * 64; d.qstride = 384;
            d.n0 = 0; d.ntiles = SEQ / 64; d.stride1 = 128; d.k1 = gqk + t0 * 128 + kvh * 64; d.v1 = gqv + t0 * 128 + kvh * 64;
            d.out = mixed + (t0 + qb * 256) * MIXW + 640 + qh * 64;
        } else {
            int uu = u - (U_SG + U_SN + U_PN + U_PG); const int grp = uu >= U_MP ? 1 : 0; if (grp) uu -= U_MP;
            const int nch = grp ? NCH_S : NCH_P;
            mlstm_summary_unit(p, smem, grp, uu / (nch * MLH), (uu / nch) % MLH, uu % nch);
        }
        if (u < U_SG + U_SN + U_PN + U_PG) attn_unit(smem, d);
    }
}

DEV void phase_mlout(const Params& p, char* smem, int l) {
    constexpr int QB_S = DEC_SEQ / 256;
    constexpr int U_MS = DEC_BATCH * MLH * NCH_S, U_MP = BATCH * MLH * NCH_P, U_CB = DEC_BATCH * GQH * QB_S;
    const int tid = get_tid(), lane = tid & 63, wave = tid >> 6;
    for (int tk = blockIdx.x + gridDim.x * wave; tk < U_CB * 4; tk += gridDim.x * 8) {
        const int uu = tk >> 2, sl = tk & 3;
        const int qb = uu % QB_S, qh = (uu / QB_S) % GQH, b = uu / (QB_S * GQH);
        const float* p0 = (const float*)(p.ws + WS_PART) + (size_t)(2 * uu) * PART_STRIDE; const float* p1 = p0 + PART_STRIDE;
        const int q = sl * 64 + (lane >> 1) + 32 * 0, d0 = (lane & 1) * 32;
#pragma unroll
        for (int hq = 0; hq < 2; ++hq) {
            const int qq = q + 32 * hq;
            const float m0 = p0[256 * 64 + qq], m1 = p1[256 * 64 + qq], l0 = p0[256 * 64 + 256 + qq], l1 = p1[256 * 64 + 256 + qq];
            const float m = fmaxf(m0, m1), w0 = fexp2(m0 - m), w1 = fexp2(m1 - m);
            const float inv = 1.f / (l0 * w0 + l1 * w1);
            bf16_t* dst = (bf16_t*)(p.ws + WS_MIXED) + ((size_t)NP + (size_t)b * DEC_SEQ + qb * 256 + qq) * MIXW + 640 + qh * 64 + d0;
#pragma unroll
            for (int i = 0; i < 8; ++i) {
                const f4v a = *(const f4v*)(p0 + (size_t)qq * 64 + d0 + 4 * i), bb = *(const f4v*)(p1 + (size_t)qq * 64 + d0 + 4 * i);
                u2v pk; pk[0] = pack2((a[0] * w0 + bb[0] * w1) * inv, (a[1] * w0 + bb[1] * w1) * inv); pk[1] = pack2((a[2] * w0 + bb[2] * w1) * inv, (a[3] * w0 + bb[3] * w1) * inv);
                *(u2v*)(dst + 4 * i) = pk;
            }
        }
    }
    for (int u = blockIdx.x; u < U_MS + U_MP; u += gridDim.x) {
        const int grp = u < U_MS ? 1 : 0; const int uu = grp ? u : u - U_MS; const int nch = grp ? NCH_S : NCH_P;
        mlstm_output_unit(p, smem, l, grp, uu / (nch * MLH), (uu / nch) % MLH, uu % nch);
    }
}

constexpr int N_PHASES = 2 + 9 * DEPTH;
#ifndef EMU
typedef const __attribute__((address_space(4))) Params* KParamsPtr;
DEV void load_params(Params& p) {
    KParamsPtr kp = (KParamsPtr)__builtin_amdgcn_kernarg_segment_ptr();
    asm volatile("" : "+s"(kp));
#pragma unroll
    for (int i = 0; i < N_IN; ++i) p.in[i] = kp->in[i];
    p.out = kp->out; p.ws = kp->ws; p.ph0 = kp->ph0; p.ph1 = kp->ph1;
}
#endif
#ifdef EMU
static char emu_smem[SMEM_BYTES + 64];
#endif
__global__ void __launch_bounds__(512, 2) mega_kernel(Params p_) {
    const int ph0 = p_.ph0, ph1 = p_.ph1;
#ifdef EMU
    char* smem = emu_smem;
#define GRID_SYNC() do {} while (0)
#else
    extern __shared__ __attribute__((aligned(16))) char smem[];
    if (threadIdx.x == 0) *(u4v*)(smem + SMEM_XB) = (u4v){0u, 0u, 0u, 0u};
    __syncthreads();
    (void)xcd_barrier_post((unsigned*)(p_.ws + WS_BAR), (volatile LAS unsigned*)(smem + SMEM_XB));
    const bool multi = (ph1 - ph0) > 1;
#define GRID_SYNC() do { if (multi) { KParamsPtr kpb = (KParamsPtr)__builtin_amdgcn_kernarg_segment_ptr(); asm volatile("" : "+s"(kpb)); \
        XcdBarrier xb; xb.bar = (unsigned*)(kpb->ws + WS_BAR); xb.x = xb_xcc_id(); xb.st = (volatile LAS unsigned*)(smem + SMEM_XB); xcd_barrier(xb); } } while (0)
#endif
    int ph = 0;
#ifndef KIND_MASK
#define KIND_MASK 0x3ff
#endif
#ifdef EMU
#define LOAD_PARAMS() const Params& p = p_
#else
#define LOAD_PARAMS() Params p; load_params(p)
#endif
#ifndef DOUBLE_MASK
#define DOUBLE_MASK 0
#endif
#define PH_KIND() (ph == 0 ? 0 : ph == 1 + 9 * DEPTH ? 1 : 1 + (ph - 1) % 9)
#define RUN_PHASE(body) do { if (((KIND_MASK >> PH_KIND()) & 1) && ph >= ph0 && ph < ph1) { \
    if (DOUBLE_MASK && ((DOUBLE_MASK >> PH_KIND()) & 1)) { { const int rep_ = 1; LOAD_PARAMS(); body; } GRID_SYNC(); } \
    { const int rep_ = 0; LOAD_PARAMS(); body; } if (ph + 1 < ph1) GRID_SYNC(); } ++ph; } while (0)
    RUN_PHASE(phase_ada(p, smem));
    for (int l = 0; l < DEPTH; ++l) {
        RUN_PHASE(phase_rows<0>(p, smem, l));
        RUN_PHASE(phase_inproj<0>(p, smem, l));
        RUN_PHASE(phase_attn(p, smem, l, l + DEPTH * rep_));
        RUN_PHASE(phase_mlout(p, smem, l));
        RUN_PHASE(phase_outproj<0>(p, smem, l));
        RUN_PHASE(phase_rows<1>(p, smem, l));
        RUN_PHASE(phase_topk(p, smem));
        RUN_PHASE(phase_gateup<0>(p, smem, l));
        RUN_PHASE(phase_down<0>(p, smem, l));
    }
    RUN_PHASE(phase_rows<0>(p, smem, DEPTH));
#ifdef PROBE_BARRIERS
    for (int i = 0; i < PROBE_BARRIERS; ++i) GRID_SYNC();
#endif
}

#if !defined(EMU) && defined(PROBE_KIND)
__global__ void __launch_bounds__(512, 2) probe_kernel(Params p) {
    extern __shared__ __attribute__((aligned(16))) char smem[];
    for (int r = 0; r < PROBE_REPS; ++r) {
#if PROBE_KIND == 8
        phase_gateup<PROBE_VAR>(p, smem, 1);
#elif PROBE_KIND == 9
        phase_down<PROBE_VAR>(p, smem, 1);
#elif PROBE_KIND == 2
        phase_inproj<PROBE_VAR>(p, smem, 1);
#elif PROBE_KIND == 5
        phase_outproj<PROBE_VAR>(p, smem, 1);
#elif PROBE_KIND == 0
        phase_ada(p, smem);
#elif PROBE_KIND == 1
        phase_rows<0>(p, smem, 1);
#elif PROBE_KIND == 6
        phase_rows<1>(p, smem, 1);
#elif PROBE_KIND == 7
        phase_topk(p, smem);
#elif PROBE_KIND == 3
        phase_attn(p, smem, 1, 8 + r);
#elif PROBE_KIND == 4
        phase_mlout(p, smem, 1);
#endif
        __syncthreads();
    }
}
#endif
#ifndef EMU
#ifndef MK_N_LAUNCHES
#define MK_N_LAUNCHES 1
#endif
extern "C" void kernel_launch(void* const* d_in, const int* in_sizes, int n_in, void* d_out, int out_size, void* d_ws, size_t ws_size, hipStream_t stream) {
    (void)in_sizes; (void)n_in; (void)out_size; (void)ws_size;
    static int grid = 0;
    if (!grid) {
        int dev = 0, cus = 0, per_cu = 0;
        (void)hipGetDevice(&dev);
        (void)hipDeviceGetAttribute(&cus, hipDeviceAttributeMultiprocessorCount, dev);
        (void)hipFuncSetAttribute((const void*)mega_kernel, hipFuncAttributeMaxDynamicSharedMemorySize, SMEM_BYTES);
        (void)hipOccupancyMaxActiveBlocksPerMultiprocessor(&per_cu, mega_kernel, 512, SMEM_BYTES);
        grid = cus * (per_cu < 1 ? per_cu : 1);
        if (grid <= 0) grid = cus;
    }
    (void)hipMemsetAsync((char*)d_ws + WS_BAR, 0, WS_BAR_BYTES, stream);
    Params p = {};
    for (int i = 0; i < N_IN; ++i) p.in[i] = (const float*)d_in[i];
    p.out = (float*)d_out; p.ws = (char*)d_ws;
#if MK_N_LAUNCHES == 1
    p.ph0 = 0; p.ph1 = N_PHASES;
    mega_kernel<<<dim3(grid), dim3(512), SMEM_BYTES, stream>>>(p);
#ifdef PROBE_KIND
    (void)hipFuncSetAttribute((const void*)probe_kernel, hipFuncAttributeMaxDynamicSharedMemorySize, SMEM_BYTES);
    probe_kernel<<<dim3(grid), dim3(512), SMEM_BYTES, stream>>>(p);
#endif
#else
    for (int ph = 0; ph < N_PHASES; ++ph) { p.ph0 = ph; p.ph1 = ph + 1; mega_kernel<<<dim3(grid), dim3(512), SMEM_BYTES, stream>>>(p); }
#endif
}
#endif
```

Measured before the change: 1.302 ms.

## Warm weights during grid barriers, split attention KV, store residuals as bf16

While waiting at grid barriers, non-leader waves now pre-load the weight rows the next GEMM phase will use, so those rows are already in cache. Attention KV is split into more partial units (three for GQA, two for neighbourhood attention), and the partial results are merged in a wider combine step. The residual and intermediate row buffers (U, X1, XBUF) change from fp32 to bf16, and row loads and stores are vectorised. Topk work is also redistributed and the attention K/V tiles are double-buffered. This adds precision risk on the residual stream and more partial-buffer traffic and shared memory.

```diff
diff --git a/kernel.hip b/kernel.hip
--- a/kernel.hip
+++ b/kernel.hip
@@ -88,7 +88,10 @@
 constexpr int N_MLSUM = (BATCH * NCH_P + DEC_BATCH * NCH_S) * MLH * 2;
 constexpr size_t WS_MLSUM = al256(WS_YE + (size_t)NEXP * SLOTS * D * 2);
 constexpr int PART_STRIDE = 256 * 64 + 512;
-constexpr int N_PART = DEC_BATCH * GQH * (DEC_SEQ / 256) * 2;
+constexpr int GQ_SPLIT = 3;
+constexpr int NA_SPLIT = 2;
+constexpr int N_PART_GQ = DEC_BATCH * GQH * (DEC_SEQ / 256) * GQ_SPLIT;
+constexpr int N_PART = N_PART_GQ + DEC_BATCH * NAH * (DEC_SEQ / 256) * NA_SPLIT;
 constexpr size_t WS_PART = al256(WS_MLSUM + (size_t)N_MLSUM * MLSUM_STRIDE * 4);
 constexpr size_t WS_TOTAL = al256(WS_PART + (size_t)N_PART * PART_STRIDE * 4);
 
@@ -244,9 +247,11 @@
     }
     nloc = mine > 0u ? mine : 1u; nx = cnt > 0u ? cnt : 1u;
 }
-__device__ __forceinline__ void xcd_barrier(const XcdBarrier& b) {
+template <class Warm>
+__device__ __forceinline__ void xcd_barrier(const XcdBarrier& b, Warm&& warm) {
     asm volatile("s_waitcnt vmcnt(0)" ::: "memory");
     __syncthreads();
+    if (threadIdx.x >= 64) warm();
     if (threadIdx.x == 0) {
         unsigned* bar = b.bar;
         __builtin_amdgcn_s_waitcnt(0);
@@ -293,6 +298,21 @@
 DEV float buf_load_f32(BufRsrc r, unsigned voff, unsigned soff) { return __builtin_bit_cast(float, __builtin_amdgcn_raw_buffer_load_b32(r, voff, soff, 0)); }
 DEV u4v buf_load_b128(BufRsrc r, unsigned voff, unsigned soff) { return __builtin_amdgcn_raw_buffer_load_b128(r, voff, soff, 0); }
 #endif
+template <int ROWB, int NROWS, int NL>
+DEV void warm_rows(const float* w, unsigned col_byte0, unsigned ldb, int tw) {
+    constexpr int TPR = (ROWB >> 7) + 1, N = NROWS * TPR;
+    unsigned v[NL];
+#pragma unroll
+    for (int j = 0; j < NL; ++j) {
+        int L = tw + 448 * j; L = L < N ? L : N - 1;
+        const int r = L / TPR, s = L - r * TPR; int bo = s * 128; bo = bo < ROWB ? bo : ROWB - 4;
+        v[j] = *(const unsigned*)((const char*)w + (size_t)r * ldb + col_byte0 + bo);
+    }
+#ifndef EMU
+#pragma unroll
+    for (int j = 0; j < NL; ++j) asm volatile("" :: "v"(v[j]));
+#endif
+}
 #ifdef EMU
 #define WAVE_SYNC() do { (void)__shfl(0, 0); } while (0)
 #else
@@ -535,20 +555,19 @@
     const int tid = get_tid(), lane = tid & 63, wave = tid >> 6;
     float* W16 = (float*)smem;
     const bool need_w = (MODE == 1) || (l < DEPTH);
-    if (need_w) {
-        for (int i = tid; i < D * 4; i += 512) {
-            const int k = i >> 2, q = i & 3;
-            const float* src = (MODE == 1) ? p.in[I_RW] + ((size_t)l * D + k) * 16 + q * 4 : p.in[I_WIN] + ((size_t)l * D + k) * PROJ_W + 2176 + q * 4;
-            *(f4v*)(W16 + k * W16ROW + q * 4) = *(const f4v*)src;
-        }
-    }
-    __syncthreads();
     const float* mods = (const float*)(p.ws + WS_MODS);
+    auto ld4 = [&](const float* src, float (&a)[EPL]) {
+#pragma unroll
+        for (int j = 0; j < 4; ++j) { const f4v x = *(const f4v*)(src + 4 * lane + 256 * j); a[4 * j] = x[0]; a[4 * j + 1] = x[1]; a[4 * j + 2] = x[2]; a[4 * j + 3] = x[3]; }
+    };
+    auto ld4h = [&](const bf16_t* src, float (&a)[EPL]) {
+#pragma unroll
+        for (int j = 0; j < 4; ++j) { const u2v y = *(const u2v*)(src + 4 * lane + 256 * j);
+            a[4 * j] = bf2f((bf16_t)(y[0] & 0xffffu)); a[4 * j + 1] = bf2f((bf16_t)(y[0] >> 16)); a[4 * j + 2] = bf2f((bf16_t)(y[1] & 0xffffu)); a[4 * j + 3] = bf2f((bf16_t)(y[1] >> 16)); }
+    };
     auto load_row = [&](int t, float (&vr)[EPL], int& ms) {
-        const float* rp = (MODE == 1) ? (const float*)(p.ws + WS_U) + (size_t)t * D
-                        : (l == 0) ? (t < NP ? p.in[I_XP] + (size_t)t * D : p.in[I_XS] + (size_t)(t - NP) * D) : (const float*)(p.ws + WS_X1) + (size_t)t * D;
-#pragma unroll
-        for (int j = 0; j < EPL; ++j) vr[j] = rp[lane + 64 * j];
+        if (MODE == 0 && l == 0) ld4(t < NP ? p.in[I_XP] + (size_t)t * D : p.in[I_XS] + (size_t)(t - NP) * D, vr);
+        else ld4h((const bf16_t*)(p.ws + (MODE == 1 ? WS_U : WS_X1)) + (size_t)t * D, vr);
         if (MODE == 0 && l > 0) ms = lane < 16 ? ((const int*)(p.ws + WS_TOKSLOT))[(size_t)t * 16 + lane] : -1;
     };
     const int tstride = gridDim.x * 8;
@@ -557,18 +576,46 @@
         const int t0 = blockIdx.x * 8 + wave;
         if (t0 < NT) load_row(t0, vr, ms);
     }
+    if (need_w) {
+        for (int i = tid; i < D * 4; i += 512) {
+            const int k = i >> 2, q = i & 3;
+            const float* src = (MODE == 1) ? p.in[I_RW] + ((size_t)l * D + k) * 16 + q * 4 : p.in[I_WIN] + ((size_t)l * D + k) * PROJ_W + 2176 + q * 4;
+            *(f4v*)(W16 + (((k >> 8) * 4 + (k & 3)) * 64 + ((k >> 2) & 63)) * W16ROW + q * 4) = *(const f4v*)src;
+        }
+    }
+    constexpr bool HAS_LN = true;
+    const bool do_ln = !(MODE == 0 && l == 0);
+    float g[EPL], bb[EPL];
+    if (do_ln) {
+        const int li = (MODE == 0) ? (l - 1) * 2 + 1 : l * 2;
+        const float* lg = p.in[I_LNG] + (size_t)li * D; const float* lb = p.in[I_LNB] + (size_t)li * D;
+        ld4(lg, g); ld4(lb, bb);
+    } else {
+#pragma unroll
+        for (int j = 0; j < EPL; ++j) { g[j] = 1.f; bb[j] = 0.f; }
+    }
+    (void)HAS_LN;
+    __syncthreads();
     for (int t = blockIdx.x * 8 + wave; t < NT; t += tstride) {
         const int cnd = tok_cond(t);
         float vn[EPL]; int msn = -1;
 #pragma unroll
         for (int j = 0; j < EPL; ++j) vn[j] = 0.f;
         if (t + tstride < NT) load_row(t + tstride, vn, msn);
+        float gv[EPL], s1[EPL], s0[EPL];
+        if (MODE == 0 && l > 0) {
+            const float* g2 = mods + ((size_t)(l - 1) * NCOND + cnd) * 6 * D + 5 * D;
+            ld4(g2, gv);
+        }
+        if (MODE == 1 || l < DEPTH) {
+            const float* sh = mods + ((size_t)l * NCOND + cnd) * 6 * D + (MODE == 1 ? 3 * D : 0); const float* sc = sh + D;
+            ld4(sc, s1); ld4(sh, s0);
+        }
         float v[EPL];
         if (MODE == 0 && l > 0) {
-            const float* g2 = mods + ((size_t)(l - 1) * NCOND + cnd) * 6 * D + 5 * D;
-            float f[EPL], gv[EPL];
-#pragma unroll
-            for (int j = 0; j < EPL; ++j) { f[j] = 0.f; gv[j] = g2[lane + 64 * j]; }
+            float f[EPL];
+#pragma unroll
+            for (int j = 0; j < EPL; ++j) f[j] = 0.f;
             const int myslot = ms;
             unsigned vm = (unsigned)__ballot(myslot >= 0);
             while (vm) {
@@ -576,7 +623,8 @@
                 const int slot = __shfl(myslot, e);
                 const bf16_t* yr = (const bf16_t*)(p.ws + WS_YE) + ((size_t)e * SLOTS + slot) * D;
 #pragma unroll
-                for (int j = 0; j < EPL; ++j) f[j] += bf2f(yr[lane + 64 * j]);
+                for (int j = 0; j < 4; ++j) { const u2v y = *(const u2v*)(yr + 4 * lane + 256 * j);
+                    f[4 * j] += bf2f((bf16_t)(y[0] & 0xffffu)); f[4 * j + 1] += bf2f((bf16_t)(y[0] >> 16)); f[4 * j + 2] += bf2f((bf16_t)(y[1] & 0xffffu)); f[4 * j + 3] += bf2f((bf16_t)(y[1] >> 16)); }
             }
 #pragma unroll
             for (int j = 0; j < EPL; ++j) v[j] = ALPHA * vr[j] + gv[j] * f[j];
@@ -587,12 +635,7 @@
 #pragma unroll
         for (int j = 0; j < EPL; ++j) vr[j] = vn[j];
         ms = msn;
-        if (!(MODE == 0 && l == 0)) {
-            const int li = (MODE == 0) ? (l - 1) * 2 + 1 : l * 2;
-            const float* lg = p.in[I_LNG] + (size_t)li * D; const float* lb = p.in[I_LNB] + (size_t)li * D;
-            float g[EPL], bb[EPL];
-#pragma unroll
-            for (int j = 0; j < EPL; ++j) { g[j] = lg[lane + 64 * j]; bb[j] = lb[lane + 64 * j]; }
+        if (do_ln) {
             float s = 0.f;
 #pragma unroll
             for (int j = 0; j < EPL; ++j) s += v[j];
@@ -601,21 +644,24 @@
 #pragma unroll
             for (int j = 0; j < EPL; ++j) { const float dlt = v[j] - mu; q += dlt * dlt; }
             const float rstd = frsqrt(wave_sum(q) * (1.f / D) + EPS);
-            float* dst = (MODE == 1) ? (float*)(p.ws + WS_X1) + (size_t)t * D
-                       : (l == DEPTH) ? (t < NP ? p.out + O_YP + (size_t)t * D : p.out + O_YS + (size_t)(t - NP) * D) : (float*)(p.ws + WS_XBUF) + (size_t)t * D;
-#pragma unroll
-            for (int j = 0; j < EPL; ++j) { v[j] = (v[j] - mu) * rstd * g[j] + bb[j]; dst[lane + 64 * j] = v[j]; }
+#pragma unroll
+            for (int j = 0; j < EPL; ++j) v[j] = (v[j] - mu) * rstd * g[j] + bb[j];
+            if (MODE == 0 && l == DEPTH) {
+                float* dst = t < NP ? p.out + O_YP + (size_t)t * D : p.out + O_YS + (size_t)(t - NP) * D;
+#pragma unroll
+                for (int j = 0; j < 4; ++j) { f4v x; x[0] = v[4 * j]; x[1] = v[4 * j + 1]; x[2] = v[4 * j + 2]; x[3] = v[4 * j + 3]; *(f4v*)(dst + 4 * lane + 256 * j) = x; }
+            } else {
+                bf16_t* dst = (bf16_t*)(p.ws + (MODE == 1 ? WS_X1 : WS_XBUF)) + (size_t)t * D;
+#pragma unroll
+                for (int j = 0; j < 4; ++j) { u2v pk; pk[0] = pack2(v[4 * j], v[4 * j + 1]); pk[1] = pack2(v[4 * j + 2], v[4 * j + 3]); *(u2v*)(dst + 4 * lane + 256 * j) = pk; }
+            }
         }
         if (MODE == 1 || l < DEPTH) {
-            const float* sh = mods + ((size_t)l * NCOND + cnd) * 6 * D + (MODE == 1 ? 3 * D : 0); const float* sc = sh + D;
             bf16_t* hb = (bf16_t*)(p.ws + (MODE == 1 ? WS_H2 : WS_HMOD)) + (size_t)t * D;
-            {
-                float s1[EPL], s0[EPL];
-#pragma unroll
-                for (int j = 0; j < EPL; ++j) { s1[j] = sc[lane + 64 * j]; s0[j] = sh[lane + 64 * j]; }
-#pragma unroll
-                for (int j = 0; j < EPL; ++j) { v[j] = v[j] * (1.f + s1[j]) + s0[j]; hb[lane + 64 * j] = f2bf(v[j]); }
-            }
+#pragma unroll
+            for (int j = 0; j < EPL; ++j) v[j] = v[j] * (1.f + s1[j]) + s0[j];
+#pragma unroll
+            for (int j = 0; j < 4; ++j) { u2v pk; pk[0] = pack2(v[4 * j], v[4 * j + 1]); pk[1] = pack2(v[4 * j + 2], v[4 * j + 3]); *(u2v*)(hb + 4 * lane + 256 * j) = pk; }
             CFENCE();
             float a16[16];
 #pragma unroll
@@ -740,8 +786,11 @@
         topk_quad<DEC_SEQ / 256>(p, smem, valid, NP + b * DEC_SEQ, CAP_S, BATCH * CAP_P + b * CAP_S, e, wave >> 2, wave & 3, lane);
         __syncthreads();
     }
-    const int gw = (gridDim.x - 1 - blockIdx.x) + gridDim.x * wave, nw = gridDim.x * 8;
-    for (int u = gw; u < UP; u += nw) { const int b = u / NEXP, e = u % NEXP; topk_wave<SEQ / 64>(p, b * SEQ, CAP_P, b * CAP_P, e, lane); }
+    const int G = (int)gridDim.x, skip = G >= 4 * NSB ? NSB : 0, nb = G - skip;
+    if ((int)blockIdx.x >= skip) {
+        const int gw = ((int)blockIdx.x - skip) + nb * wave, nw = nb * 8;
+        for (int u = gw; u < UP; u += nw) { const int b = u / NEXP, e = u % NEXP; topk_wave<SEQ / 64>(p, b * SEQ, CAP_P, b * CAP_P, e, lane); }
+    }
 }
 
 DEV void store_head_f32(float* dst_f32, const f16v& v0, const f16v& v1, int h) {
@@ -855,13 +904,29 @@
     }
 }
 
+DEV void warm_inproj(const Params& p, int l, int tw) {
+    constexpr int NJ4 = 11, NMB = NT / 256, RPX = (NMB % 8 == 0) ? NMB / 8 : NMB, TPC = RPX * NJ4;
+#ifdef IP_FORCE_FULL
+    constexpr int FT = IP_FORCE_FULL;
+#else
+    constexpr int FT = (NMB % 8 == 0 && TPC > 32) ? 32 : 0;
+#endif
+    constexpr int UPC = FT + 2 * (TPC - FT), NCHUNK = (NMB % 8 == 0) ? 8 : 1;
+    const UnitIter it = unit_iter(NCHUNK * UPC);
+    if (it.i >= it.end) return;
+    const int v = it.i % UPC;
+    if (v >= FT) return;
+    const int j4 = v / RPX;
+    warm_rows<1024, 128, 3>(p.in[I_WIN] + (size_t)l * D * PROJ_W, (unsigned)(256 * j4) * 4u, PROJ_W * 4, tw);
+}
+
 template <int VAR>
 DEV void phase_outproj(const Params& p, char* smem, int l) {
     constexpr int NC = D / 128, NU = (NT / 256) * NC;
     const int tid = get_tid(), lane = tid & 63, wave = tid >> 6, wm = wave & 3, wn = wave >> 2, h = lane >> 5, l31 = lane & 31;
     const bf16_t* mixed = (const bf16_t*)(p.ws + WS_MIXED);
     const float* mods = (const float*)(p.ws + WS_MODS);
-    float* U = (float*)(p.ws + WS_U);
+    bf16_t* U = (bf16_t*)(p.ws + WS_U);
     constexpr int NMB = NT / 256, RPX = (NMB % 8 == 0) ? NMB / 8 : NMB;
     const UnitIter it = unit_iter(NU);
     for (int u = it.i; u < it.end; u += it.step) {
@@ -888,17 +953,29 @@
                 for (int i = 0; i < 8; ++i) {
                     const int r = (lane >> 3) + 8 * i, t = t0 + r;
                     const f4v a = *(const f4v*)(stg + r * LROW + (lane & 7) * 16);
-                    const float* xr = (l == 0) ? (t < NP ? p.in[I_XP] + (size_t)t * D : p.in[I_XS] + (size_t)(t - NP) * D) : (const float*)(p.ws + WS_XBUF) + (size_t)t * D;
-                    const f4v xv = *(const f4v*)(xr + f0);
+                    f4v xv;
+                    if (l == 0) xv = *(const f4v*)((t < NP ? p.in[I_XP] + (size_t)t * D : p.in[I_XS] + (size_t)(t - NP) * D) + f0);
+                    else { const u2v y = *(const u2v*)((const bf16_t*)(p.ws + WS_XBUF) + (size_t)t * D + f0);
+                           xv[0] = bf2f((bf16_t)(y[0] & 0xffffu)); xv[1] = bf2f((bf16_t)(y[0] >> 16)); xv[2] = bf2f((bf16_t)(y[1] & 0xffffu)); xv[3] = bf2f((bf16_t)(y[1] >> 16)); }
                     f4v o;
 #pragma unroll
                     for (int q = 0; q < 4; ++q) o[q] = ALPHA * xv[q] + gv[q] * a[q];
-                    *(f4v*)(U + (size_t)t * D + f0) = o;
+                    u2v pk; pk[0] = pack2(o[0], o[1]); pk[1] = pack2(o[2], o[3]);
+                    *(u2v*)(U + (size_t)t * D + f0) = pk;
                 }
                 WAVE_SYNC();
             }
         });
     }
+}
+
+DEV void warm_outproj(const Params& p, int l, int tw) {
+    constexpr int NC = D / 128, NU = (NT / 256) * NC;
+    constexpr int NMB = NT / 256, RPX = (NMB % 8 == 0) ? NMB / 8 : NMB;
+    const UnitIter it = unit_iter(NU);
+    if (it.i >= it.end) return;
+    const int cbk = (it.i / RPX) % NC;
+    warm_rows<512, 256, 3>(p.in[I_WOUT] + (size_t)l * MIXW * D, (unsigned)(cbk * 128) * 4u, D * 4, tw);
 }
 
 template <int VAR>
@@ -977,6 +1054,26 @@
         });
         }
     }
+}
+
+DEV void warm_gateup(const Params& p, int l, int tw) {
+    constexpr int NRB = SLOTS / 256, NCB = EH / 128, NU = NEXP * NCB * NRB;
+    constexpr int TPC = NU / 8;
+#ifdef GU_FORCE_HALF
+    constexpr int HT = GU_FORCE_HALF;
+#else
+    constexpr int HT = (NU % 8 == 0 && TPC % 32 == 16) ? 16 : 0;
+#endif
+    constexpr int UPC = TPC + HT;
+    const bool chunked = (gridDim.x & 7) == 0 && (NU & 7) == 0;
+    const UnitIter it = unit_iter(chunked ? 8 * UPC : NU);
+    if (it.i >= it.end) return;
+    int u = it.i;
+    if (chunked) { const int x = it.i / UPC, v = it.i % UPC; if (v >= TPC - HT) return; u = x * TPC + v; }
+    const int cbk = (u / NRB) % NCB, e = u / (NRB * NCB);
+    const size_t mo = ((size_t)l * NEXP + e) * D * EH;
+    warm_rows<512, 128, 2>(p.in[I_WG] + mo, (unsigned)(cbk * 128) * 4u, EH * 4, tw);
+    warm_rows<512, 128, 2>(p.in[I_WU] + mo, (unsigned)(cbk * 128) * 4u, EH * 4, tw);
 }
 
 template <int VAR>
@@ -1011,6 +1108,13 @@
         });
     }
 }
+DEV void warm_down(const Params& p, int l, int tw) {
+    constexpr int NRB = SLOTS / 256, NCB = D / 256, NU = NEXP * NCB * NRB;
+    const UnitIter it = unit_iter(NU);
+    if (it.i >= it.end) return;
+    const int u = it.i, cbk = (u / NRB) % NCB, e = u / (NRB * NCB);
+    warm_rows<1024, 128, 3>(p.in[I_WD] + ((size_t)l * NEXP + e) * EH * D, (unsigned)(cbk * 256) * 4u, D * 4, tw);
+}
 
 struct AttnDesc {
     const bf16_t* q; int qstride;
@@ -1027,7 +1131,7 @@
 DEV int na_row_start(int r) { int s = r - KR / 2; s = s < 0 ? 0 : s; return s > ROWS - KR ? ROWS - KR : s; }
 DEV void attn_unit(char* smem, const AttnDesc& d) {
     const int tid = get_tid(), lane = tid & 63, wave = tid >> 6, h = lane >> 5, l31 = lane & 31;
-    char* Ks = smem; char* Vs = smem + 2 * ATT_TILE; float* rpbS = (float*)(smem + 4 * ATT_TILE);
+    char* Ks = smem; char* Vs = smem + 4 * ATT_TILE; float* rpbS = (float*)(smem + 8 * ATT_TILE);
     if (d.na) { for (int i = tid; i < 15 * 31; i += 512) rpbS[i] = d.rpb[i] * 1.4426950408889634f; }
     const bf16_t* qp = d.q + (size_t)(wave * 32 + l31) * d.qstride + h * 8;
     s8v qf[4];
@@ -1036,54 +1140,115 @@
     float m_run = -1e30f, l_run = 0.f;
     f16v o[2]; o[0] = f16zero(); o[1] = f16zero();
     const int srow = tid >> 3, sch = tid & 7;
-    u4v kreg, vreg;
-    auto gload = [&](int t) {
-        const bf16_t *kp, *vp;
-        if (t < d.n0) { const size_t off = (size_t)(t * 64 + srow) * d.stride0 + sch * 8; kp = d.k0 + off; vp = d.v0 + off; }
-        else { const size_t off = (size_t)((t - d.n0) * 64 + srow) * d.stride1 + sch * 8; kp = d.k1 + off; vp = d.v1 + off; }
-        kreg = *(const u4v*)kp; vreg = *(const u4v*)vp;
+    u4v kreg[2], vreg[2];
+    auto gload = [&](int st) {
+#pragma unroll
+        for (int u = 0; u < 2; ++u) {
+            int t = 2 * st + u; t = t < d.ntiles ? t : d.ntiles - 1;
+            const bf16_t *kp, *vp;
+            if (t < d.n0) { const size_t off = (size_t)(t * 64 + srow) * d.stride0 + sch * 8; kp = d.k0 + off; vp = d.v0 + off; }
+            else { const size_t off = (size_t)((t - d.n0) * 64 + srow) * d.stride1 + sch * 8; kp = d.k1 + off; vp = d.v1 + off; }
+            kreg[u] = *(const u4v*)kp; vreg[u] = *(const u4v*)vp;
+        }
     };
-    auto lstore = [&](int buf) { *(u4v*)(Ks + buf * ATT_TILE + srow * LROW + sch * 16) = kreg; *(u4v*)(Vs + buf * ATT_TILE + srow * LROW + sch * 16) = vreg; };
+    auto lstore = [&](int buf) {
+#pragma unroll
+        for (int u = 0; u < 2; ++u) { *(u4v*)(Ks + (buf * 2 + u) * ATT_TILE + srow * LROW + sch * 16) = kreg[u]; *(u4v*)(Vs + (buf * 2 + u) * ATT_TILE + srow * LROW + sch * 16) = vreg[u]; }
+    };
     const int qr = d.r0 + (wave >> 1), qw = (wave & 1) * 32 + l31;
     const int rs = na_row_start(qr);
     int cs = qw - KC / 2; cs = cs < 0 ? 0 : (cs > GRIDW - KC ? GRIDW - KC : cs);
-    gload(0); lstore(0);
-    __syncthreads();
-    for (int t = 0; t < d.ntiles; ++t) {
-        const int buf = t & 1;
-        if (t + 1 < d.ntiles) gload(t + 1);
+    constexpr float C2 = ATT_SCALE * 1.4426950408889634f;
+    const unsigned vlane = (unsigned)(4 * h + ((lane & 15) >> 2)) * LROW + (unsigned)((((lane >> 4) & 1) * 16 + 4 * (lane & 3)) * 2);
+    auto tile_body = [&](int slot, int t) {
         const bool local = d.na && t >= d.n0;
         const int kr = d.rlo + (t - d.n0);
         const bool active = !local || (kr >= rs && kr < rs + KR);
-        if (active) {
-            const char* kb = Ks + buf * ATT_TILE + l31 * LROW + h * 16;
-            f16v sa[2];
-#pragma unroll
-            for (int kt = 0; kt < 2; ++kt) {
-                sa[kt] = f16zero();
-#pragma unroll
-                for (int s = 0; s < 4; ++s) { const s8v kf = *(const s8v*)(kb + kt * 32 * LROW + s * 32); sa[kt] = mfma32(kf, qf[s], sa[kt]); }
+        if (!active) return;
+        const char* kb = Ks + slot * ATT_TILE + l31 * LROW + h * 16;
+        f16v sa[2];
+#pragma unroll
+        for (int kt = 0; kt < 2; ++kt) {
+            sa[kt] = f16zero();
+#pragma unroll
+            for (int s = 0; s < 4; ++s) { const s8v kf = *(const s8v*)(kb + kt * 32 * LROW + s * 32); sa[kt] = mfma32(kf, qf[s], sa[kt]); }
+        }
+        float mx = -1e30f;
+        if (local) {
+#pragma unroll
+            for (int kt = 0; kt < 2; ++kt)
+#pragma unroll
+                for (int r = 0; r < 16; ++r) {
+                    const int kc = kt * 32 + (r & 3) + 8 * (r >> 2) + 4 * h;
+                    const bool inw = kc >= cs && kc < cs + KC;
+                    const int bi = (kr - qr + 7) * 31 + (kc - qw + 15);
+                    const float v = inw ? sa[kt][r] * C2 + rpbS[inw ? bi : 0] : -1e30f;
+                    sa[kt][r] = v; mx = fmaxf(mx, v);
+                }
+        } else {
+#pragma unroll
+            for (int kt = 0; kt < 2; ++kt)
+#pragma unroll
+                for (int r = 0; r < 16; ++r) mx = fmaxf(mx, sa[kt][r]);
+            mx *= C2;
+        }
+        mx = fmaxf(mx, __shfl_xor(mx, 32));
+        if (__ballot(mx > m_run) != 0ull) {
+            const float m_new = fmaxf(m_run, mx);
+            const float alpha = fexp2(m_run - m_new);
+            l_run *= alpha; m_run = m_new;
+            o[0] *= alpha; o[1] *= alpha;
+        }
+        float ps = 0.f;
+        if (local) {
+#pragma unroll
+            for (int kt = 0; kt < 2; ++kt)
+#pragma unroll
+                for (int r = 0; r < 16; ++r) { const float pv = fexp2(sa[kt][r] - m_run); sa[kt][r] = pv; ps += pv; }
+        } else {
+#pragma unroll
+            for (int kt = 0; kt < 2; ++kt)
+#pragma unroll
+                for (int r = 0; r < 16; ++r) { const float pv = fexp2(sa[kt][r] * C2 - m_run); sa[kt][r] = pv; ps += pv; }
+        }
+        l_run += ps;
+        const char* vb = Vs + slot * ATT_TILE + vlane;
+#pragma unroll
+        for (int ks = 0; ks < 4; ++ks) {
+            const int kt = ks >> 1, rb = 8 * (ks & 1);
+            u4v pk; pk[0] = pack2(sa[kt][rb], sa[kt][rb + 1]); pk[1] = pack2(sa[kt][rb + 2], sa[kt][rb + 3]);
+            pk[2] = pack2(sa[kt][rb + 4], sa[kt][rb + 5]); pk[3] = pack2(sa[kt][rb + 6], sa[kt][rb + 7]);
+            const s8v pf = __builtin_bit_cast(s8v, pk);
+            const char* vk = vb + (kt * 32 + 16 * (ks & 1)) * LROW;
+#pragma unroll
+            for (int dt = 0; dt < 2; ++dt) {
+                const s4v lo = lds_tr16(vk + dt * 64), hi = lds_tr16(vk + 8 * LROW + dt * 64);
+                s8v vf; vf[0] = lo[0]; vf[1] = lo[1]; vf[2] = lo[2]; vf[3] = lo[3]; vf[4] = hi[0]; vf[5] = hi[1]; vf[6] = hi[2]; vf[7] = hi[3];
+                o[dt] = mfma32(vf, pf, o[dt]);
             }
-            constexpr float C2 = ATT_SCALE * 1.4426950408889634f;
+        }
+    };
+    const int nst = (d.ntiles + 1) >> 1;
+    gload(0); lstore(0);
+    __syncthreads();
+    for (int st = 0; st < nst; ++st) {
+        const int buf = st & 1;
+        if (st + 1 < nst) gload(st + 1);
+        if (!d.na && 2 * st + 1 < d.ntiles) {
+            const char* kb = Ks + (buf * 2) * ATT_TILE + l31 * LROW + h * 16;
+            f16v sa[4];
+#pragma unroll
+            for (int i = 0; i < 4; ++i) {
+                sa[i] = f16zero();
+#pragma unroll
+                for (int s = 0; s < 4; ++s) { const s8v kf = *(const s8v*)(kb + (i >> 1) * ATT_TILE + (i & 1) * 32 * LROW + s * 32); sa[i] = mfma32(kf, qf[s], sa[i]); }
+            }
             float mx = -1e30f;
-            if (local) {
-#pragma unroll
-                for (int kt = 0; kt < 2; ++kt)
-#pragma unroll
-                    for (int r = 0; r < 16; ++r) {
-                        const int kc = kt * 32 + (r & 3) + 8 * (r >> 2) + 4 * h;
-                        const bool inw = kc >= cs && kc < cs + KC;
-                        const int bi = (kr - qr + 7) * 31 + (kc - qw + 15);
-                        const float v = inw ? sa[kt][r] * C2 + rpbS[inw ? bi : 0] : -1e30f;
-                        sa[kt][r] = v; mx = fmaxf(mx, v);
-                    }
-            } else {
-#pragma unroll
-                for (int kt = 0; kt < 2; ++kt)
-#pragma unroll
-                    for (int r = 0; r < 16; ++r) mx = fmaxf(mx, sa[kt][r]);
-                mx *= C2;
-            }
+#pragma unroll
+            for (int i = 0; i < 4; ++i)
+#pragma unroll
+                for (int r = 0; r < 16; ++r) mx = fmaxf(mx, sa[i][r]);
+            mx *= C2;
             mx = fmaxf(mx, __shfl_xor(mx, 32));
             if (__ballot(mx > m_run) != 0ull) {
                 const float m_new = fmaxf(m_run, mx);
@@ -1092,35 +1257,32 @@
                 o[0] *= alpha; o[1] *= alpha;
             }
             float ps = 0.f;
-            if (local) {
-#pragma unroll
-                for (int kt = 0; kt < 2; ++kt)
-#pragma unroll
-                    for (int r = 0; r < 16; ++r) { const float pv = fexp2(sa[kt][r] - m_run); sa[kt][r] = pv; ps += pv; }
-            } else {
-#pragma unroll
-                for (int kt = 0; kt < 2; ++kt)
-#pragma unroll
-                    for (int r = 0; r < 16; ++r) { const float pv = fexp2(sa[kt][r] * C2 - m_run); sa[kt][r] = pv; ps += pv; }
+            const char* vb = Vs + (buf * 2) * ATT_TILE + vlane;
+#pragma unroll
+            for (int i = 0; i < 4; ++i) {
+#pragma unroll
+                for (int r = 0; r < 16; ++r) { const float pv = fexp2(sa[i][r] * C2 - m_run); sa[i][r] = pv; ps += pv; }
+#pragma unroll
+                for (int hf = 0; hf < 2; ++hf) {
+                    const int rb = 8 * hf;
+                    u4v pk; pk[0] = pack2(sa[i][rb], sa[i][rb + 1]); pk[1] = pack2(sa[i][rb + 2], sa[i][rb + 3]);
+                    pk[2] = pack2(sa[i][rb + 4], sa[i][rb + 5]); pk[3] = pack2(sa[i][rb + 6], sa[i][rb + 7]);
+                    const s8v pf = __builtin_bit_cast(s8v, pk);
+                    const char* vk = vb + (i >> 1) * ATT_TILE + ((i & 1) * 32 + 16 * hf) * LROW;
+#pragma unroll
+                    for (int dt = 0; dt < 2; ++dt) {
+                        const s4v lo = lds_tr16(vk + dt * 64), hi = lds_tr16(vk + 8 * LROW + dt * 64);
+                        s8v vf; vf[0] = lo[0]; vf[1] = lo[1]; vf[2] = lo[2]; vf[3] = lo[3]; vf[4] = hi[0]; vf[5] = hi[1]; vf[6] = hi[2]; vf[7] = hi[3];
+                        o[dt] = mfma32(vf, pf, o[dt]);
+                    }
+                }
             }
             l_run += ps;
-            const char* vb = Vs + buf * ATT_TILE + (4 * h + ((lane & 15) >> 2)) * LROW + (((lane >> 4) & 1) * 16 + 4 * (lane & 3)) * 2;
-#pragma unroll
-            for (int ks = 0; ks < 4; ++ks) {
-                const int kt = ks >> 1, rb = 8 * (ks & 1);
-                u4v pk; pk[0] = pack2(sa[kt][rb], sa[kt][rb + 1]); pk[1] = pack2(sa[kt][rb + 2], sa[kt][rb + 3]);
-                pk[2] = pack2(sa[kt][rb + 4], sa[kt][rb + 5]); pk[3] = pack2(sa[kt][rb + 6], sa[kt][rb + 7]);
-                const s8v pf = __builtin_bit_cast(s8v, pk);
-                const char* vk = vb + (kt * 32 + 16 * (ks & 1)) * LROW;
-#pragma unroll
-                for (int dt = 0; dt < 2; ++dt) {
-                    const s4v lo = lds_tr16(vk + dt * 64), hi = lds_tr16(vk + 8 * LROW + dt * 64);
-                    s8v vf; vf[0] = lo[0]; vf[1] = lo[1]; vf[2] = lo[2]; vf[3] = lo[3]; vf[4] = hi[0]; vf[5] = hi[1]; vf[6] = hi[2]; vf[7] = hi[3];
-                    o[dt] = mfma32(vf, pf, o[dt]);
-                }
-            }
-        }
-        if (t + 1 < d.ntiles) lstore(buf ^ 1);
+        } else {
+            tile_body(buf * 2, 2 * st);
+            if (2 * st + 1 < d.ntiles) tile_body(buf * 2 + 1, 2 * st + 1);
+        }
+        if (st + 1 < nst) lstore(buf ^ 1);
         __syncthreads();
     }
     const float l_tot = l_run + __shfl_xor(l_run, 32);
@@ -1149,62 +1311,78 @@
 DEV float lane_prefix_sum(float v, int lane) { for (int dlt = 1; dlt < 64; dlt <<= 1) { const float o = __shfl(v, lane - dlt); if (lane >= dlt) v += o; } return v; }
 DEV float lane_prefix_max(float v, int lane) { for (int dlt = 1; dlt < 64; dlt <<= 1) { const float o = __shfl(v, lane - dlt); if (lane >= dlt) v = fmaxf(v, o); } return v; }
 
-DEV void mlstm_summary_unit(const Params& p, char* smem, int grp, int b, int head, int c) {
+constexpr int MLG = 4;
+static_assert(NCH_P % MLG == 0 && NCH_S % MLG == 0, "chunk groups");
+DEV void mlstm_summary_unit(const Params& p, char* smem, int grp, int b, int head, int c0) {
     const int tid = get_tid(), lane = tid & 63, wave = tid >> 6, h = lane >> 5, l31 = lane & 31;
-    char* KT = smem;
-    char* VT = smem + 2 * ATT_TILE;
-    float* wsS = (float*)(smem + 3 * ATT_TILE);
-    float* scal = wsS + 128;
-    const int tb = (grp == 0 ? b * SEQ : NP + b * DEC_SEQ) + c * 64;
+    float* wsS = (float*)(smem + 3 * MLG * ATT_TILE);
+    float* scal = wsS + MLG * 128;
+    const int tb0 = (grp == 0 ? b * SEQ : NP + b * DEC_SEQ) + c0 * 64;
     const float* gates = (const float*)(p.ws + WS_GATES);
-    if (wave == 0) {
-        const float* gr = gates + (size_t)(tb + lane) * 16;
+    const int tau = tid >> 3, ch = tid & 7;
+    u4v kv[MLG], vv[MLG];
+#pragma unroll
+    for (int cc = 0; cc < MLG; ++cc) {
+        const size_t off = (size_t)(tb0 + cc * 64 + tau) * 256 + head * 64 + ch * 8;
+        kv[cc] = *(const u4v*)((const bf16_t*)(p.ws + WS_MLK) + off); vv[cc] = *(const u4v*)((const bf16_t*)(p.ws + WS_MLV) + off);
+    }
+    if (wave < MLG) {
+        const int cc = wave;
+        const float* gr = gates + (size_t)(tb0 + cc * 64 + lane) * 16;
         const float i_f = gr[head], lf_f = logsigmoidf_(gr[4 + head]), i_b = gr[8 + head], lf_b = logsigmoidf_(gr[12 + head]);
         const float pf = lane_prefix_sum(lf_f, lane), pb = lane_prefix_sum(lf_b, lane);
         const float tot_f = __shfl(pf, 63), tot_b = __shfl(pb, 63);
         const float g_f = (tot_f - pf) + i_f, g_b = (pb - lf_b) + i_b;
         const float G_f = wave_max(g_f), G_b = wave_max(g_b);
-        wsS[lane] = fexp(g_f - G_f); wsS[64 + lane] = fexp(g_b - G_b);
-        if (lane == 0) { scal[0] = tot_f; scal[1] = tot_b; scal[2] = G_f; scal[3] = G_b; }
+        wsS[(cc * 2) * 64 + lane] = fexp(g_f - G_f); wsS[(cc * 2 + 1) * 64 + lane] = fexp(g_b - G_b);
+        if (lane == 0) { scal[cc * 4] = tot_f; scal[cc * 4 + 1] = tot_b; scal[cc * 4 + 2] = G_f; scal[cc * 4 + 3] = G_b; }
     }
     __syncthreads();
-    {
-        const int tau = tid >> 3, ch = tid & 7;
-        const u4v kv = *(const u4v*)((const bf16_t*)(p.ws + WS_MLK) + (size_t)(tb + tau) * 256 + head * 64 + ch * 8);
-        const u4v vv = *(const u4v*)((const bf16_t*)(p.ws + WS_MLV) + (size_t)(tb + tau) * 256 + head * 64 + ch * 8);
-        const float wf = wsS[tau], wb = wsS[64 + tau];
-#pragma unroll
-        for (int j = 0; j < 8; ++j) {
-            const bf16_t kb = (bf16_t)(kv[j >> 1] >> (16 * (j & 1))), vb = (bf16_t)(vv[j >> 1] >> (16 * (j & 1)));
-            const int dim = ch * 8 + j; const float kf = bf2f(kb);
-            *(bf16_t*)(KT + dim * LROW + tau * 2) = f2bf(kf * wf);
-            *(bf16_t*)(KT + ATT_TILE + dim * LROW + tau * 2) = f2bf(kf * wb);
-            *(bf16_t*)(VT + dim * LROW + tau * 2) = vb;
-        }
+#pragma unroll
+    for (int cc = 0; cc < MLG; ++cc) {
+        const float wf = wsS[(cc * 2) * 64 + tau], wb = wsS[(cc * 2 + 1) * 64 + tau];
+        float kf[8];
+#pragma unroll
+        for (int j = 0; j < 8; ++j) kf[j] = bf2f((bf16_t)(kv[cc][j >> 1] >> (16 * (j & 1))));
+        u4v a, bq;
+#pragma unroll
+        for (int j = 0; j < 4; ++j) { a[j] = pack2(kf[2 * j] * wf, kf[2 * j + 1] * wf); bq[j] = pack2(kf[2 * j] * wb, kf[2 * j + 1] * wb); }
+        char* base = smem + (3 * cc) * ATT_TILE + tau * LROW + ch * 16;
+        *(u4v*)(base) = a; *(u4v*)(base + ATT_TILE) = bq; *(u4v*)(base + 2 * ATT_TILE) = vv[cc];
     }
     __syncthreads();
     float* sum = (float*)(p.ws + WS_MLSUM);
-    const int sidx = ml_sidx(grp, b, head, c);
-    {
-        const int dir = wave >> 2, mi = (wave >> 1) & 1, ni = wave & 1;
-        f16v acc = f16zero();
-#pragma unroll
-        for (int s = 0; s < 4; ++s) {
-            const s8v af = *(const s8v*)(KT + dir * ATT_TILE + (mi * 32 + l31) * LROW + (16 * s + 8 * h) * 2);
-            const s8v bf = *(const s8v*)(VT + (ni * 32 + l31) * LROW + (16 * s + 8 * h) * 2);
+    const int dir = wave >> 2, mi = (wave >> 1) & 1, ni = wave & 1;
+    const unsigned vlane = (unsigned)(4 * h + ((lane & 15) >> 2)) * LROW + (unsigned)((((lane >> 4) & 1) * 16 + 4 * (lane & 3)) * 2);
+    auto trfrag = [&](const char* tile, int s4, int blk) -> s8v {
+        const char* vk = tile + vlane + (16 * s4) * LROW + blk * 64;
+        const s4v lo = lds_tr16(vk), hi = lds_tr16(vk + 8 * LROW);
+        s8v f; f[0] = lo[0]; f[1] = lo[1]; f[2] = lo[2]; f[3] = lo[3]; f[4] = hi[0]; f[5] = hi[1]; f[6] = hi[2]; f[7] = hi[3];
+        return f;
+    };
+    s8v ones;
+#pragma unroll
+    for (int q = 0; q < 8; ++q) ones[q] = (short)0x3f80;
+#pragma unroll
+    for (int cc = 0; cc < MLG; ++cc) {
+        const char* kt = smem + (3 * cc + dir) * ATT_TILE; const char* vt = smem + (3 * cc + 2) * ATT_TILE;
+        f16v acc = f16zero(), acc1 = f16zero();
+#pragma unroll
+        for (int s4 = 0; s4 < 4; ++s4) {
+            const s8v af = trfrag(kt, s4, mi), bf = trfrag(vt, s4, ni);
             acc = mfma32(af, bf, acc);
-        }
-        bf16_t* U = (bf16_t*)(sum + (size_t)(sidx * 2 + dir) * MLSUM_STRIDE);
+            if (ni == 0) acc1 = mfma32(af, ones, acc1);
+        }
+        const int sidx = ml_sidx(grp, b, head, c0 + cc);
+        float* E = sum + (size_t)(sidx * 2 + dir) * MLSUM_STRIDE;
+        bf16_t* U = (bf16_t*)E;
 #pragma unroll
         for (int r = 0; r < 16; ++r) U[(mi * 32 + (r & 3) + 8 * (r >> 2) + 4 * h) * 64 + ni * 32 + l31] = f2bf(acc[r]);
-    }
-    if (tid < 128) {
-        const int dir = tid >> 6, kd = tid & 63;
-        float s = 0.f;
-        for (int tau = 0; tau < 64; ++tau) s += bf2f(*(const bf16_t*)(KT + dir * ATT_TILE + kd * LROW + tau * 2));
-        float* E = sum + (size_t)(sidx * 2 + dir) * MLSUM_STRIDE;
-        E[ML_NU + kd] = s;
-        if (kd == 0) { E[ML_AG] = scal[dir]; E[ML_AG + 1] = scal[2 + dir]; }
+        if (ni == 0 && l31 == 0) {
+#pragma unroll
+            for (int r = 0; r < 16; ++r) E[ML_NU + mi * 32 + (r & 3) + 8 * (r >> 2) + 4 * h] = acc1[r];
+        }
+        if (tid < 2) { float* E2 = sum + (size_t)(sidx * 2 + tid) * MLSUM_STRIDE; E2[ML_AG] = scal[cc * 4 + tid]; E2[ML_AG + 1] = scal[cc * 4 + 2 + tid]; }
     }
     __syncthreads();
 }
@@ -1257,14 +1435,23 @@
 #pragma unroll
             for (int i = 0; i < 8; ++i) C[i] *= coef0;
             nst *= coef0;
-#pragma unroll 4
-            for (int st = 0; st < nsteps; ++st) {
-                const float* E = sum + (size_t)(ml_sidx(grp, b, head, dir == 0 ? st : nc - 1 - st) * 2 + dir) * MLSUM_STRIDE;
-                const float cf = __shfl(coef, st);
-                const u4v uu = *(const u4v*)((const bf16_t*)E + 8 * tid);
-#pragma unroll
-                for (int i = 0; i < 8; ++i) C[i] += cf * bf2f((bf16_t)(uu[i >> 1] >> (16 * (i & 1))));
-                if (tid < 64) nst += cf * E[ML_NU + tid];
+            for (int st0 = 0; st0 < nsteps; st0 += 8) {
+                u4v uu[8]; float nn[8], cf[8];
+#pragma unroll
+                for (int j = 0; j < 8; ++j) {
+                    const int st = st0 + j, stc = st < nsteps ? st : nsteps - 1;
+                    const float* E = sum + (size_t)(ml_sidx(grp, b, head, dir == 0 ? stc : nc - 1 - stc) * 2 + dir) * MLSUM_STRIDE;
+                    uu[j] = *(const u4v*)((const bf16_t*)E + 8 * tid);
+                    nn[j] = tid < 64 ? E[ML_NU + tid] : 0.f;
+                    const float cj = __shfl(coef, stc);
+                    cf[j] = st < nsteps ? cj : 0.f;
+                }
+#pragma unroll
+                for (int j = 0; j < 8; ++j) {
+#pragma unroll
+                    for (int i = 0; i < 8; ++i) C[i] += cf[j] * bf2f((bf16_t)(uu[j][i >> 1] >> (16 * (i & 1))));
+                    nst += cf[j] * nn[j];
+                }
             }
             m = mc;
         }
@@ -1388,63 +1575,74 @@
     __syncthreads();
 }
 
-DEV int queue_next(const Params& p, char* smem, int qi) {
+DEV int queue_fetch(const Params& p, int qi) {
+#ifdef EMU
+    unsigned* w = (unsigned*)(p.ws + WS_BAR) + QUEUE_WORD0 + 64 * qi; return (int)(*w)++;
+#else
+    return (int)__hip_atomic_fetch_add((unsigned*)(p.ws + WS_BAR) + QUEUE_WORD0 + 64 * qi, 1u, __ATOMIC_RELAXED, __HIP_MEMORY_SCOPE_AGENT);
+#endif
+}
+DEV int queue_publish(char* smem, int ticket) {
     int* slot = (int*)(smem + SMEM_XB + 32);
     __syncthreads();
-    if (threadIdx.x == 0) {
-#ifdef EMU
-        unsigned* w = (unsigned*)(p.ws + WS_BAR) + QUEUE_WORD0 + 64 * qi; *slot = (int)(*w)++;
-#else
-        *slot = (int)__hip_atomic_fetch_add((unsigned*)(p.ws + WS_BAR) + QUEUE_WORD0 + 64 * qi, 1u, __ATOMIC_RELAXED, __HIP_MEMORY_SCOPE_AGENT);
-#endif
-    }
+    if (threadIdx.x == 0) *slot = ticket;
     __syncthreads();
     return *slot;
 }
 DEV void phase_attn(const Params& p, char* smem, int l, int qi) {
     constexpr int QB_S = DEC_SEQ / 256, QB_P = SEQ / 256;
-    constexpr int U_SG = DEC_BATCH * GQH * QB_S * 2, U_SN = DEC_BATCH * NAH * QB_S, U_PN = BATCH * NAH * QB_P, U_PG = BATCH * GQH * QB_P;
-    constexpr int U_MP = BATCH * MLH * NCH_P, U_MS = DEC_BATCH * MLH * NCH_S;
+    constexpr int U_SG = DEC_BATCH * GQH * QB_S * GQ_SPLIT, U_SN = DEC_BATCH * NAH * QB_S * NA_SPLIT, U_PN = BATCH * NAH * QB_P, U_PG = BATCH * GQH * QB_P;
+    constexpr int U_MP = BATCH * MLH * (NCH_P / MLG), U_MS = DEC_BATCH * MLH * (NCH_S / MLG);
     constexpr int NU = U_SG + U_SN + U_PN + U_PG + U_MP + U_MS;
     const bf16_t* naq = (const bf16_t*)(p.ws + WS_NAQ); const bf16_t* nak = (const bf16_t*)(p.ws + WS_NAK); const bf16_t* nav = (const bf16_t*)(p.ws + WS_NAV);
     const bf16_t* gqq = (const bf16_t*)(p.ws + WS_GQQ); const bf16_t* gqk = (const bf16_t*)(p.ws + WS_GQK); const bf16_t* gqv = (const bf16_t*)(p.ws + WS_GQV);
     bf16_t* mixed = (bf16_t*)(p.ws + WS_MIXED);
+    int ticket = (int)blockIdx.x;
     for (;;) {
-        int u = queue_next(p, smem, qi);
+        int u = queue_publish(smem, ticket);
         if (u >= NU) break;
+        if (threadIdx.x == 0) ticket = queue_fetch(p, qi) + (int)gridDim.x;
 #ifdef PROBE_ATT
-        if (qi >= 8) { const int cls = u < U_SG ? 1 : u < U_SG + U_SN ? 2 : u < U_SG + U_SN + U_PN + U_PG ? 3 : 4; if (cls != PROBE_ATT) continue; }
+        if (qi >= 8) { const int cls = u < U_SN ? 2 : u < U_SG + U_SN ? 1 : u < U_SG + U_SN + U_PN + U_PG ? 3 : 4; if (cls != PROBE_ATT) continue; }
 #endif
         AttnDesc d; d.na = 0; d.r0 = 0; d.rlo = 0; d.rpb = nullptr; d.part = nullptr; d.out = nullptr; d.ostride = MIXW; d.n0 = 0; d.k0 = d.v0 = nullptr; d.stride0 = 0;
-        if (u < U_SG) {
-            const int half = u & 1, qb = (u >> 1) % QB_S, qh = (u / (2 * QB_S)) % GQH, b = u / (2 * QB_S * GQH);
+        if (u < U_SN) {
+            const int uu = u; const int part = uu % NA_SPLIT, qb = (uu / NA_SPLIT) % QB_S, hd = (uu / (NA_SPLIT * QB_S)) % NAH, b = uu / (NA_SPLIT * QB_S * NAH);
+            const size_t t0 = (size_t)NP + (size_t)b * DEC_SEQ;
+            d.q = naq + (t0 + qb * 256) * 384 + hd * 64; d.qstride = 384;
+            d.na = 1; d.r0 = qb * 4;
+            const int rlo = na_row_start(d.r0), rhi = na_row_start(d.r0 + 3) + KR;
+            constexpr int NCT = PAST / 64, L0 = 8 - NCT;
+            static_assert(NA_SPLIT == 2 && NCT < 8 && ROWS >= 16, "S-NA key split");
+            d.stride0 = 384; d.stride1 = 384;
+            if (part == 0) {
+                d.rlo = rlo; d.n0 = NCT; d.ntiles = NCT + L0;
+                const size_t co = (((size_t)b * DEPTH + l) * PAST) * 384 + hd * 64;
+                d.k0 = (const bf16_t*)(p.ws + WS_CNAK) + co; d.v0 = (const bf16_t*)(p.ws + WS_CNAV) + co;
+            } else { d.rlo = rlo + L0; d.n0 = 0; d.ntiles = (rhi - rlo) - L0; }
+            d.k1 = nak + (t0 + (size_t)d.rlo * 64) * 384 + hd * 64; d.v1 = nav + (t0 + (size_t)d.rlo * 64) * 384 + hd * 64;
+            d.rpb = p.in[I_RPB] + ((size_t)l * NAH + hd) * 15 * 31;
+            d.part = (float*)(p.ws + WS_PART) + (size_t)(N_PART_GQ + uu) * PART_STRIDE;
+        } else if (u < U_SN + U_SG) {
+            const int uu = u - U_SN;
+            const int part = uu % GQ_SPLIT, qb = (uu / GQ_SPLIT) % QB_S, qh = (uu / (GQ_SPLIT * QB_S)) % GQH, b = uu / (GQ_SPLIT * QB_S * GQH);
             const int kvh = qh / (GQH / GQKV);
-            constexpr int NCT = PAST / 64, TT = NCT + DEC_SEQ / 64, H0 = TT / 2;
+            constexpr int NCT = PAST / 64, TT = NCT + DEC_SEQ / 64, TP = TT / GQ_SPLIT;
+            static_assert(TT % GQ_SPLIT == 0 && TP % 2 == 0 && TP >= NCT, "S-GQA key split");
             const size_t tq = (size_t)NP + (size_t)b * DEC_SEQ + qb * 256;
             d.q = gqq + tq * 384 + qh * 64; d.qstride = 384;
             const bf16_t* lk = gqk + ((size_t)NP + (size_t)b * DEC_SEQ) * 128 + kvh * 64; const bf16_t* lv = gqv + ((size_t)NP + (size_t)b * DEC_SEQ) * 128 + kvh * 64;
-            if (half == 0) {
-                d.n0 = NCT; d.ntiles = H0; d.stride0 = 128;
+            d.ntiles = TP; d.stride1 = 128;
+            if (part == 0) {
+                d.n0 = NCT; d.stride0 = 128;
                 const size_t co = (((size_t)b * DEPTH + l) * PAST) * 128 + kvh * 64;
                 d.k0 = (const bf16_t*)(p.ws + WS_CGQK) + co; d.v0 = (const bf16_t*)(p.ws + WS_CGQV) + co;
-                d.k1 = lk; d.v1 = lv; d.stride1 = 128;
+                d.k1 = lk; d.v1 = lv;
             } else {
-                d.n0 = 0; d.ntiles = TT - H0; d.stride1 = 128;
-                d.k1 = lk + (size_t)(H0 - NCT) * 64 * 128; d.v1 = lv + (size_t)(H0 - NCT) * 64 * 128;
+                d.n0 = 0;
+                d.k1 = lk + (size_t)(part * TP - NCT) * 64 * 128; d.v1 = lv + (size_t)(part * TP - NCT) * 64 * 128;
             }
-            d.part = (float*)(p.ws + WS_PART) + (size_t)u * PART_STRIDE;
-        } else if (u < U_SG + U_SN) {
-            const int uu = u - U_SG; const int qb = uu % QB_S, hd = (uu / QB_S) % NAH, b = uu / (QB_S * NAH);
-            const size_t t0 = (size_t)NP + (size_t)b * DEC_SEQ;
-            d.q = naq + (t0 + qb * 256) * 384 + hd * 64; d.qstride = 384;
-            d.na = 1; d.r0 = qb * 4; d.rlo = na_row_start(d.r0);
-            const int rhi = na_row_start(d.r0 + 3) + KR;
-            d.n0 = PAST / 64; d.ntiles = d.n0 + (rhi - d.rlo); d.stride0 = 384; d.stride1 = 384;
-            const size_t co = (((size_t)b * DEPTH + l) * PAST) * 384 + hd * 64;
-            d.k0 = (const bf16_t*)(p.ws + WS_CNAK) + co; d.v0 = (const bf16_t*)(p.ws + WS_CNAV) + co;
-            d.k1 = nak + (t0 + (size_t)d.rlo * 64) * 384 + hd * 64; d.v1 = nav + (t0 + (size_t)d.rlo * 64) * 384 + hd * 64;
-            d.rpb = p.in[I_RPB] + ((size_t)l * NAH + hd) * 15 * 31;
-            d.out = mixed + (t0 + qb * 256) * MIXW + hd * 64;
+            d.part = (float*)(p.ws + WS_PART) + (size_t)uu * PART_STRIDE;
         } else if (u < U_SG + U_SN + U_PN) {
             const int uu = u - U_SG - U_SN; const int qb = uu % QB_P, hd = (uu / QB_P) % NAH, b = uu / (QB_P * NAH);
             const size_t t0 = (size_t)b * SEQ;
@@ -1460,8 +1658,8 @@
             d.out = mixed + (t0 + qb * 256) * MIXW + 640 + qh * 64;
         } else {
             int uu = u - (U_SG + U_SN + U_PN + U_PG); const int grp = uu >= U_MP ? 1 : 0; if (grp) uu -= U_MP;
-            const int nch = grp ? NCH_S : NCH_P;
-            mlstm_summary_unit(p, smem, grp, uu / (nch * MLH), (uu / nch) % MLH, uu % nch);
+            const int nch = (grp ? NCH_S : NCH_P) / MLG;
+            mlstm_summary_unit(p, smem, grp, uu / (nch * MLH), (uu / nch) % MLH, (uu % nch) * MLG);
         }
         if (u < U_SG + U_SN + U_PN + U_PG) attn_unit(smem, d);
     }
@@ -1471,24 +1669,44 @@
     constexpr int QB_S = DEC_SEQ / 256;
     constexpr int U_MS = DEC_BATCH * MLH * NCH_S, U_MP = BATCH * MLH * NCH_P, U_CB = DEC_BATCH * GQH * QB_S;
     const int tid = get_tid(), lane = tid & 63, wave = tid >> 6;
-    for (int tk = blockIdx.x + gridDim.x * wave; tk < U_CB * 4; tk += gridDim.x * 8) {
-        const int uu = tk >> 2, sl = tk & 3;
-        const int qb = uu % QB_S, qh = (uu / QB_S) % GQH, b = uu / (QB_S * GQH);
-        const float* p0 = (const float*)(p.ws + WS_PART) + (size_t)(2 * uu) * PART_STRIDE; const float* p1 = p0 + PART_STRIDE;
-        const int q = sl * 64 + (lane >> 1) + 32 * 0, d0 = (lane & 1) * 32;
-#pragma unroll
-        for (int hq = 0; hq < 2; ++hq) {
-            const int qq = q + 32 * hq;
-            const float m0 = p0[256 * 64 + qq], m1 = p1[256 * 64 + qq], l0 = p0[256 * 64 + 256 + qq], l1 = p1[256 * 64 + 256 + qq];
-            const float m = fmaxf(m0, m1), w0 = fexp2(m0 - m), w1 = fexp2(m1 - m);
-            const float inv = 1.f / (l0 * w0 + l1 * w1);
-            bf16_t* dst = (bf16_t*)(p.ws + WS_MIXED) + ((size_t)NP + (size_t)b * DEC_SEQ + qb * 256 + qq) * MIXW + 640 + qh * 64 + d0;
-#pragma unroll
-            for (int i = 0; i < 8; ++i) {
-                const f4v a = *(const f4v*)(p0 + (size_t)qq * 64 + d0 + 4 * i), bb = *(const f4v*)(p1 + (size_t)qq * 64 + d0 + 4 * i);
-                u2v pk; pk[0] = pack2((a[0] * w0 + bb[0] * w1) * inv, (a[1] * w0 + bb[1] * w1) * inv); pk[1] = pack2((a[2] * w0 + bb[2] * w1) * inv, (a[3] * w0 + bb[3] * w1) * inv);
-                *(u2v*)(dst + 4 * i) = pk;
-            }
+    constexpr int U_CN = DEC_BATCH * NAH * QB_S;
+    auto combine = [&](const float* p0, int nparts, bf16_t* dst0, int sl8) {
+        const int qq = sl8 * 32 + (lane >> 1), d0 = (lane & 1) * 32;
+        f4v ov[3][8]; float mp[3], lp[3];
+#pragma unroll
+        for (int s3 = 0; s3 < 3; ++s3) {
+            const float* ps = p0 + (size_t)(s3 < nparts ? s3 : 0) * PART_STRIDE;
+#pragma unroll
+            for (int i = 0; i < 8; ++i) ov[s3][i] = *(const f4v*)(ps + (size_t)qq * 64 + d0 + 4 * i);
+            mp[s3] = ps[256 * 64 + qq]; lp[s3] = ps[256 * 64 + 256 + qq];
+        }
+        float wp[3], m = -1e30f, den = 0.f;
+#pragma unroll
+        for (int s3 = 0; s3 < 3; ++s3) { if (s3 >= nparts) mp[s3] = -1e30f; m = fmaxf(m, mp[s3]); }
+#pragma unroll
+        for (int s3 = 0; s3 < 3; ++s3) { wp[s3] = s3 < nparts ? fexp2(mp[s3] - m) : 0.f; den += s3 < nparts ? lp[s3] * wp[s3] : 0.f; }
+        const float inv = 1.f / den;
+#pragma unroll
+        for (int s3 = 0; s3 < 3; ++s3) wp[s3] *= inv;
+        bf16_t* dst = dst0 + (size_t)qq * MIXW + d0;
+#pragma unroll
+        for (int i = 0; i < 4; ++i) {
+            const f4v a = ov[0][2 * i] * wp[0] + ov[1][2 * i] * wp[1] + ov[2][2 * i] * wp[2], c = ov[0][2 * i + 1] * wp[0] + ov[1][2 * i + 1] * wp[1] + ov[2][2 * i + 1] * wp[2];
+            u4v pk; pk[0] = pack2(a[0], a[1]); pk[1] = pack2(a[2], a[3]); pk[2] = pack2(c[0], c[1]); pk[3] = pack2(c[2], c[3]);
+            *(u4v*)(dst + 8 * i) = pk;
+        }
+    };
+    static_assert(GQ_SPLIT <= 3 && NA_SPLIT == 2, "combine");
+    for (int tk = blockIdx.x + gridDim.x * wave; tk < (U_CB + U_CN) * 8; tk += gridDim.x * 8) {
+        const int sl8 = tk & 7;
+        if (tk < U_CB * 8) {
+            const int uu = tk >> 3, qb = uu % QB_S, qh = (uu / QB_S) % GQH, b = uu / (QB_S * GQH);
+            combine((const float*)(p.ws + WS_PART) + (size_t)(GQ_SPLIT * uu) * PART_STRIDE, GQ_SPLIT,
+                    (bf16_t*)(p.ws + WS_MIXED) + ((size_t)NP + (size_t)b * DEC_SEQ + qb * 256) * MIXW + 640 + qh * 64, sl8);
+        } else {
+            const int uu = (tk >> 3) - U_CB, qb = uu % QB_S, hd = (uu / QB_S) % NAH, b = uu / (QB_S * NAH);
+            combine((const float*)(p.ws + WS_PART) + (size_t)(N_PART_GQ + NA_SPLIT * uu) * PART_STRIDE, NA_SPLIT,
+                    (bf16_t*)(p.ws + WS_MIXED) + ((size_t)NP + (size_t)b * DEC_SEQ + qb * 256) * MIXW + hd * 64, sl8);
         }
     }
     for (int u = blockIdx.x; u < U_MS + U_MP; u += gridDim.x) {
@@ -1516,14 +1734,17 @@
 #ifdef EMU
     char* smem = emu_smem;
 #define GRID_SYNC() do {} while (0)
+#define GRID_SYNC_W(warm) do {} while (0)
 #else
     extern __shared__ __attribute__((aligned(16))) char smem[];
     if (threadIdx.x == 0) *(u4v*)(smem + SMEM_XB) = (u4v){0u, 0u, 0u, 0u};
     __syncthreads();
     (void)xcd_barrier_post((unsigned*)(p_.ws + WS_BAR), (volatile LAS unsigned*)(smem + SMEM_XB));
     const bool multi = (ph1 - ph0) > 1;
-#define GRID_SYNC() do { if (multi) { KParamsPtr kpb = (KParamsPtr)__builtin_amdgcn_kernarg_segment_ptr(); asm volatile("" : "+s"(kpb)); \
-        XcdBarrier xb; xb.bar = (unsigned*)(kpb->ws + WS_BAR); xb.x = xb_xcc_id(); xb.st = (volatile LAS unsigned*)(smem + SMEM_XB); xcd_barrier(xb); } } while (0)
+#define GRID_SYNC_W(warm) do { if (multi) { KParamsPtr kpb = (KParamsPtr)__builtin_amdgcn_kernarg_segment_ptr(); asm volatile("" : "+s"(kpb)); \
+        XcdBarrier xb; xb.bar = (unsigned*)(kpb->ws + WS_BAR); xb.x = xb_xcc_id(); xb.st = (volatile LAS unsigned*)(smem + SMEM_XB); \
+        xcd_barrier(xb, [&]() { const int tw = get_tid() - 64; (void)tw; warm; }); } } while (0)
+#define GRID_SYNC() GRID_SYNC_W((void)0)
 #endif
     int ph = 0;
 #ifndef KIND_MASK
@@ -1538,19 +1759,25 @@
 #define DOUBLE_MASK 0
 #endif
 #define PH_KIND() (ph == 0 ? 0 : ph == 1 + 9 * DEPTH ? 1 : 1 + (ph - 1) % 9)
-#define RUN_PHASE(body) do { if (((KIND_MASK >> PH_KIND()) & 1) && ph >= ph0 && ph < ph1) { \
+#define RUN_PHASE_W(body, warm) do { if (((KIND_MASK >> PH_KIND()) & 1) && ph >= ph0 && ph < ph1) { \
     if (DOUBLE_MASK && ((DOUBLE_MASK >> PH_KIND()) & 1)) { { const int rep_ = 1; LOAD_PARAMS(); body; } GRID_SYNC(); } \
-    { const int rep_ = 0; LOAD_PARAMS(); body; } if (ph + 1 < ph1) GRID_SYNC(); } ++ph; } while (0)
+    { const int rep_ = 0; LOAD_PARAMS(); body; } if (ph + 1 < ph1) GRID_SYNC_W(warm); } ++ph; } while (0)
+#define RUN_PHASE(body) RUN_PHASE_W(body, (void)0)
+#ifndef NO_WARM
+#define WARM(call) do { LOAD_PARAMS(); call; } while (0)
+#else
+#define WARM(call) (void)0
+#endif
     RUN_PHASE(phase_ada(p, smem));
     for (int l = 0; l < DEPTH; ++l) {
-        RUN_PHASE(phase_rows<0>(p, smem, l));
+        RUN_PHASE_W(phase_rows<0>(p, smem, l), WARM(warm_inproj(p, l, tw)));
         RUN_PHASE(phase_inproj<0>(p, smem, l));
         RUN_PHASE(phase_attn(p, smem, l, l + DEPTH * rep_));
-        RUN_PHASE(phase_mlout(p, smem, l));
+        RUN_PHASE_W(phase_mlout(p, smem, l), WARM(warm_outproj(p, l, tw)));
         RUN_PHASE(phase_outproj<0>(p, smem, l));
         RUN_PHASE(phase_rows<1>(p, smem, l));
-        RUN_PHASE(phase_topk(p, smem));
-        RUN_PHASE(phase_gateup<0>(p, smem, l));
+        RUN_PHASE_W(phase_topk(p, smem), WARM(warm_gateup(p, l, tw)));
+        RUN_PHASE_W(phase_gateup<0>(p, smem, l), WARM(warm_down(p, l, tw)));
         RUN_PHASE(phase_down<0>(p, smem, l));
     }
     RUN_PHASE(phase_rows<0>(p, smem, DEPTH));
```

New measurement: 1.238 ms. -5.0%, faster.
